# Kernel tuning notes

Hardware: AMD Instinct MI355X
Metric: run time of the kernel (lower is better)

## Reference

```python
"""One inference step (prompt group + sample group) of a hybrid decoder layer stack.

Per layer (pre-RMSNorm, plain residual adds):
  h = RMSNorm(x)
  one combined input projection h @ w_in -> [q | k | v | conv value | conv gate]
    head groups 0..11 (768 wide): dilated sliding-window attention, every head runs the
      three (window, dilation) branches (128,1), (512,4), (2048,16) over causally gathered
      strided keys (distances 0, d, 2d, ..., window), T5 relative-position bias, branch
      outputs combined weighted by their softmax denominators
    channel group (256 wide): Conformer convolution module (GLU -> causal depthwise conv
      width 31 -> LayerNorm over channels -> swish)
  concat over head groups -> one output projection (its conv slice is the module's
    final pointwise projection)
  x += CrossAttn(RMSNorm(x), memory K/V)   (4 heads, head dim 256, 256 memory tokens)
  x += SwiGLU(RMSNorm(x))
final RMSNorm.

Inputs:
  x_prompt (BATCH, SEQ, D_MODEL), x_sample (DEC_BATCH, DEC_SEQ, D_MODEL),
  mem_prompt (BATCH, 256, D_MODEL),
  cache_win_k / cache_win_v (DEPTH, DEC_BATCH, min(2048, PAST_LEN), 12, 64)  last positions' keys/values
  cache_conv (DEPTH, DEC_BATCH, 30, 256)   last 30 post-GLU conv inputs
  cache_mem_k / cache_mem_v (DEPTH, DEC_BATCH, 256, 4, 256)   memory keys/values
  followed by the weights.
Returns the tuple
  (y_prompt (BATCH, SEQ, D_MODEL),
   y_sample (DEC_BATCH, DEC_SEQ, D_MODEL),
   prompt_win_k, prompt_win_v (DEPTH, BATCH, min(2048, SEQ), 12, 64),
   prompt_conv (DEPTH, BATCH, 30, 256),
   prompt_mem_k, prompt_mem_v (DEPTH, BATCH, 256, 4, 256),
   sample_win_k, sample_win_v (DEPTH, DEC_BATCH, min(2048, PAST_LEN), 12, 64)  updated buffers,
   sample_conv (DEPTH, DEC_BATCH, 30, 256)  updated buffer)
"""
import math
import jax, jax.numpy as jnp
from jax import lax

D_MODEL = 1024
BATCH = 4
SEQ = 8192
DEPTH = 1
DEC_BATCH = 32
DEC_SEQ = 8
PAST_LEN = 16384

HEAD_DIM = 64
N_ATT_HEADS = 12
ATT_WIDTH = N_ATT_HEADS * HEAD_DIM
CONV_WIDTH = D_MODEL - ATT_WIDTH
MIX_WIDTH = ATT_WIDTH + CONV_WIDTH
CONV_K = 31
DILATED_BRANCHES = ((128, 1), (512, 4), (2048, 16))
MAX_WINDOW = 2048
N_BUCKETS = 32
MAX_EXACT = N_BUCKETS // 2
MAX_DISTANCE = 2048
N_MEM = 256
X_HEADS = 4
X_HEAD_DIM = D_MODEL // X_HEADS
D_FF = -(-(8 * D_MODEL) // (3 * 256)) * 256
EPS = 1e-6
ATT_SCALE = HEAD_DIM ** -0.5
X_SCALE = X_HEAD_DIM ** -0.5


def rmsnorm(x, g):
    xf = x.astype(jnp.float32)
    xf = xf * lax.rsqrt(jnp.mean(xf * xf, axis=-1, keepdims=True) + EPS)
    return (xf * g.astype(jnp.float32)).astype(x.dtype)


def layernorm(x, g, b):
    xf = x.astype(jnp.float32)
    mu = jnp.mean(xf, axis=-1, keepdims=True)
    xc = xf - mu
    var = jnp.mean(xc * xc, axis=-1, keepdims=True)
    return (xc * lax.rsqrt(var + EPS) * g.astype(jnp.float32) + b.astype(jnp.float32)).astype(x.dtype)


def t5_bucket(dist):
    n = dist.astype(jnp.int32)
    nf = jnp.maximum(n, MAX_EXACT).astype(jnp.float32)
    large = MAX_EXACT + (jnp.log(nf / MAX_EXACT) / math.log(MAX_DISTANCE / MAX_EXACT)
                         * (N_BUCKETS - MAX_EXACT)).astype(jnp.int32)
    large = jnp.minimum(large, N_BUCKETS - 1)
    return jnp.where(n < MAX_EXACT, n, large)


def rel_bias(table, dist):
    return jnp.moveaxis(table[t5_bucket(dist)], -1, 0).astype(jnp.float32)


def masked_softmax_stats(s, valid):
    s = jnp.where(valid, s, -jnp.inf)
    m = jnp.max(s, axis=-1, keepdims=True)
    p = jnp.exp(s - m)
    den = jnp.sum(p, axis=-1, keepdims=True)
    return p / den, (m + jnp.log(den))[..., 0]


def combine_branches(outs, lses):
    lse = jnp.stack(lses, 0)
    w = jnp.exp(lse - jnp.max(lse, axis=0, keepdims=True))
    w = w / jnp.sum(w, axis=0, keepdims=True)
    o = jnp.sum(w[..., None] * jnp.stack(outs, 0).astype(jnp.float32), axis=0)
    return o.astype(outs[0].dtype)


def dilated_branch_prompt(q, k, v, table, dilation, steps):
    S, H, hd = q.shape
    L = S // dilation
    nb = -(-L // steps)
    Lp = nb * steps

    def to_blocks(t):
        t = t.reshape(L, dilation, H, hd).transpose(1, 0, 2, 3)
        t = jnp.pad(t, ((0, 0), (0, Lp - L), (0, 0), (0, 0)))
        return t.reshape(dilation, nb, steps, H, hd)

    def with_prev(t):
        prev = jnp.pad(t[:, :-1], ((0, 0), (1, 0), (0, 0), (0, 0), (0, 0)))
        return jnp.concatenate([prev, t], axis=2)

    qb = to_blocks(q)
    kk = with_prev(to_blocks(k))
    vv = with_prev(to_blocks(v))
    qi = jnp.arange(steps)[:, None]
    kj = jnp.arange(2 * steps)[None, :]
    sub_dist = steps + qi - kj
    band = (sub_dist >= 0) & (sub_dist <= steps)
    blk = jnp.arange(nb)[:, None, None]
    valid = band[None] & (blk * steps + kj[None] - steps >= 0)
    bias = rel_bias(table, dilation * jnp.maximum(sub_dist, 0))
    s = jnp.einsum('gnqhd,gnkhd->gnhqk', qb, kk).astype(jnp.float32) * ATT_SCALE + bias[None, None]
    p, lse = masked_softmax_stats(s, valid[None, :, None])
    o = jnp.einsum('gnhqk,gnkhd->gnqhd', p.astype(v.dtype), vv)
    o = o.reshape(dilation, Lp, H, hd)[:, :L].transpose(1, 0, 2, 3).reshape(S, H, hd)
    lse = lse.transpose(0, 1, 3, 2).reshape(dilation, Lp, H)[:, :L].transpose(1, 0, 2).reshape(S, H)
    return o, lse


def dilated_attention_prompt(q, k, v, table):
    def one(args):
        qs, ks, vs = args
        outs, lses = [], []
        for window, dil in DILATED_BRANCHES:
            o, l = dilated_branch_prompt(qs, ks, vs, table, dil, window // dil)
            outs.append(o)
            lses.append(l)
        return combine_branches(outs, lses)
    return lax.map(one, (q, k, v))


def dilated_attention_sample(q, kc, vc, table, buf_len):
    T = q.shape[1]
    outs, lses = [], []
    for window, dil in DILATED_BRANCHES:
        steps = window // dil
        i = jnp.arange(T)[:, None]
        j = jnp.arange(steps + 1)
        idx = buf_len + i - j[None, :] * dil
        valid = idx >= 0
        idxc = jnp.maximum(idx, 0)
        kg = kc[:, idxc]
        vg = vc[:, idxc]
        bias = rel_bias(table, j * dil)
        s = jnp.einsum('bthd,btjhd->bhtj', q, kg).astype(jnp.float32) * ATT_SCALE + bias[None, :, None, :]
        p, lse = masked_softmax_stats(s, valid[None, None])
        outs.append(jnp.einsum('bhtj,btjhd->bthd', p.astype(vc.dtype), vg))
        lses.append(lse.transpose(0, 2, 1))
    return combine_branches(outs, lses)


def mixer_inputs(h, w_in):
    N, T, _ = h.shape
    q, k, v, a, g = jnp.split(h @ w_in, [ATT_WIDTH, 2 * ATT_WIDTH, 3 * ATT_WIDTH,
                                         3 * ATT_WIDTH + CONV_WIDTH], axis=-1)
    shp = (N, T, N_ATT_HEADS, HEAD_DIM)
    u = a * jax.nn.sigmoid(g)
    return q.reshape(shp), k.reshape(shp), v.reshape(shp), u


def causal_dwconv(u_full, conv_w, conv_b):
    y = lax.conv_general_dilated(u_full, conv_w[:, None, :].astype(u_full.dtype), window_strides=(1,),
                                 padding='VALID', dimension_numbers=('NWC', 'WIO', 'NWC'),
                                 feature_group_count=CONV_WIDTH)
    return y + conv_b


def mixer_outputs(att, u_full, conv_w, conv_b, ln_g, ln_b, w_out):
    N, T = att.shape[:2]
    c = jax.nn.silu(layernorm(causal_dwconv(u_full, conv_w, conv_b), ln_g, ln_b))
    return jnp.concatenate([att.reshape(N, T, ATT_WIDTH), c], axis=-1) @ w_out


def mem_kv(mem, g, w_k, w_v):
    N, M, _ = mem.shape
    m = rmsnorm(mem, g)
    return ((m @ w_k).reshape(N, M, X_HEADS, X_HEAD_DIM),
            (m @ w_v).reshape(N, M, X_HEADS, X_HEAD_DIM))


def cross_attend(h, mk, mv, w_q, w_o):
    N, T, _ = h.shape
    q = (h @ w_q).reshape(N, T, X_HEADS, X_HEAD_DIM)
    s = jnp.einsum('bthd,bmhd->bhtm', q, mk).astype(jnp.float32) * X_SCALE
    p = jax.nn.softmax(s, axis=-1).astype(mv.dtype)
    o = jnp.einsum('bhtm,bmhd->bthd', p, mv).reshape(N, T, X_HEADS * X_HEAD_DIM)
    return o @ w_o


def swiglu(h, w_gate, w_up, w_down):
    return (jax.nn.silu(h @ w_gate) * (h @ w_up)) @ w_down


def setup_inputs(seed: int = 0) -> dict:
    key = jax.random.key(seed)
    ks = jax.random.split(key, 32)
    f32 = jnp.float32
    buf_len = min(MAX_WINDOW, PAST_LEN)

    def nrm(k, shape, scale=1.0):
        return jax.random.normal(k, shape, f32) * scale

    def gain(k, shape):
        return 1.0 + 0.05 * jax.random.normal(k, shape, f32)

    return {
        'x_prompt': nrm(ks[0], (BATCH, SEQ, D_MODEL)),
        'x_sample': nrm(ks[1], (DEC_BATCH, DEC_SEQ, D_MODEL)),
        'mem_prompt': nrm(ks[2], (BATCH, N_MEM, D_MODEL)),
        'cache_win_k': nrm(ks[3], (DEPTH, DEC_BATCH, buf_len, N_ATT_HEADS, HEAD_DIM)),
        'cache_win_v': nrm(ks[4], (DEPTH, DEC_BATCH, buf_len, N_ATT_HEADS, HEAD_DIM)),
        'cache_conv': nrm(ks[5], (DEPTH, DEC_BATCH, CONV_K - 1, CONV_WIDTH), 0.5),
        'cache_mem_k': nrm(ks[6], (DEPTH, DEC_BATCH, N_MEM, X_HEADS, X_HEAD_DIM)),
        'cache_mem_v': nrm(ks[7], (DEPTH, DEC_BATCH, N_MEM, X_HEADS, X_HEAD_DIM)),
        'rpb_table': nrm(ks[8], (N_BUCKETS, N_ATT_HEADS), 0.5),
        'norm_mix_g': gain(ks[9], (DEPTH, D_MODEL)),
        'w_in': nrm(ks[10], (DEPTH, D_MODEL, 3 * ATT_WIDTH + 2 * CONV_WIDTH), D_MODEL ** -0.5),
        'conv_w': nrm(ks[11], (DEPTH, CONV_K, CONV_WIDTH), CONV_K ** -0.5),
        'conv_b': nrm(ks[12], (DEPTH, CONV_WIDTH), 0.02),
        'conv_ln_g': gain(ks[13], (DEPTH, CONV_WIDTH)),
        'conv_ln_b': nrm(ks[14], (DEPTH, CONV_WIDTH), 0.02),
        'w_out': nrm(ks[15], (DEPTH, MIX_WIDTH, D_MODEL), MIX_WIDTH ** -0.5),
        'norm_x_g': gain(ks[16], (DEPTH, D_MODEL)),
        'norm_mem_g': gain(ks[17], (DEPTH, D_MODEL)),
        'w_xq': nrm(ks[18], (DEPTH, D_MODEL, X_HEADS * X_HEAD_DIM), D_MODEL ** -0.5),
        'w_xk': nrm(ks[19], (DEPTH, D_MODEL, X_HEADS * X_HEAD_DIM), D_MODEL ** -0.5),
        'w_xv': nrm(ks[20], (DEPTH, D_MODEL, X_HEADS * X_HEAD_DIM), D_MODEL ** -0.5),
        'w_xo': nrm(ks[21], (DEPTH, X_HEADS * X_HEAD_DIM, D_MODEL), (X_HEADS * X_HEAD_DIM) ** -0.5),
        'norm_ffn_g': gain(ks[22], (DEPTH, D_MODEL)),
        'w_ffn_gate': nrm(ks[23], (DEPTH, D_MODEL, D_FF), D_MODEL ** -0.5),
        'w_ffn_up': nrm(ks[24], (DEPTH, D_MODEL, D_FF), D_MODEL ** -0.5),
        'w_ffn_down': nrm(ks[25], (DEPTH, D_FF, D_MODEL), D_FF ** -0.5),
        'norm_final_g': gain(ks[26], (D_MODEL,)),
    }


def reference(x_prompt, x_sample, mem_prompt, cache_win_k, cache_win_v, cache_conv,
              cache_mem_k, cache_mem_v, rpb_table, norm_mix_g, w_in, conv_w, conv_b,
              conv_ln_g, conv_ln_b, w_out, norm_x_g, norm_mem_g, w_xq, w_xk, w_xv, w_xo,
              norm_ffn_g, w_ffn_gate, w_ffn_up, w_ffn_down, norm_final_g):
    buf_len = cache_win_k.shape[2]
    keep_p = min(MAX_WINDOW, x_prompt.shape[1])
    xp, xs = x_prompt, x_sample
    p_wk, p_wv, p_conv, p_mk, p_mv = [], [], [], [], []
    s_wk, s_wv, s_conv = [], [], []
    for l in range(DEPTH):
        q, k, v, u = mixer_inputs(rmsnorm(xp, norm_mix_g[l]), w_in[l])
        att = dilated_attention_prompt(q, k, v, rpb_table)
        u_full = jnp.pad(u, ((0, 0), (CONV_K - 1, 0), (0, 0)))
        xp = xp + mixer_outputs(att, u_full, conv_w[l], conv_b[l], conv_ln_g[l], conv_ln_b[l], w_out[l])
        p_wk.append(k[:, -keep_p:])
        p_wv.append(v[:, -keep_p:])
        p_conv.append(u_full[:, -(CONV_K - 1):])
        mk, mv = mem_kv(mem_prompt, norm_mem_g[l], w_xk[l], w_xv[l])
        p_mk.append(mk)
        p_mv.append(mv)
        xp = xp + cross_attend(rmsnorm(xp, norm_x_g[l]), mk, mv, w_xq[l], w_xo[l])
        xp = xp + swiglu(rmsnorm(xp, norm_ffn_g[l]), w_ffn_gate[l], w_ffn_up[l], w_ffn_down[l])

        q, k, v, u = mixer_inputs(rmsnorm(xs, norm_mix_g[l]), w_in[l])
        kc = jnp.concatenate([cache_win_k[l].astype(k.dtype), k], axis=1)
        vc = jnp.concatenate([cache_win_v[l].astype(v.dtype), v], axis=1)
        att = dilated_attention_sample(q, kc, vc, rpb_table, buf_len)
        u_full = jnp.concatenate([cache_conv[l].astype(u.dtype), u], axis=1)
        xs = xs + mixer_outputs(att, u_full, conv_w[l], conv_b[l], conv_ln_g[l], conv_ln_b[l], w_out[l])
        s_wk.append(kc[:, -buf_len:])
        s_wv.append(vc[:, -buf_len:])
        s_conv.append(u_full[:, -(CONV_K - 1):])
        xs = xs + cross_attend(rmsnorm(xs, norm_x_g[l]), cache_mem_k[l], cache_mem_v[l], w_xq[l], w_xo[l])
        xs = xs + swiglu(rmsnorm(xs, norm_ffn_g[l]), w_ffn_gate[l], w_ffn_up[l], w_ffn_down[l])

    y_prompt = rmsnorm(xp, norm_final_g)
    y_sample = rmsnorm(xs, norm_final_g)
    return (y_prompt, y_sample,
            jnp.stack(p_wk), jnp.stack(p_wv), jnp.stack(p_conv), jnp.stack(p_mk), jnp.stack(p_mv),
            jnp.stack(s_wk), jnp.stack(s_wv), jnp.stack(s_conv))
```

## Files before the change

### kernel.hip

```cpp
#include <hip/hip_runtime.h>
#include <hip/hip_cooperative_groups.h>
#include <cstdio>
#include <cstdint>
namespace cg = cooperative_groups;

#ifndef MK_COOP
#define MK_COOP 1
#endif

#define LAS __attribute__((address_space(3)))
typedef unsigned short bf16_t;
typedef short bf16x8 __attribute__((ext_vector_type(8)));
typedef short s16x4 __attribute__((ext_vector_type(4)));
typedef float f32x2 __attribute__((ext_vector_type(2)));
typedef float f32x4 __attribute__((ext_vector_type(4)));
typedef float f32x16 __attribute__((ext_vector_type(16)));
typedef unsigned u32x2 __attribute__((ext_vector_type(2)));
typedef unsigned u32x4 __attribute__((ext_vector_type(4)));
typedef __bf16 bf16x2_t __attribute__((ext_vector_type(2)));

__device__ __forceinline__ unsigned pkbf(float lo, float hi) { f32x2 v = {lo, hi}; bf16x2_t b = __builtin_convertvector(v, bf16x2_t); return __builtin_bit_cast(unsigned, b); }
__device__ __forceinline__ float bf_lo(unsigned w) { return __uint_as_float(w << 16); }
__device__ __forceinline__ float bf_hi(unsigned w) { return __uint_as_float(w & 0xffff0000u); }
__device__ __forceinline__ int fresh_lane() { int t = __builtin_amdgcn_mbcnt_hi(~0u, __builtin_amdgcn_mbcnt_lo(~0u, 0u)); asm volatile("" : "+v"(t)); return t; }
__device__ __forceinline__ float fast_exp2(float x) { return __builtin_amdgcn_exp2f(x); }
__device__ __forceinline__ float fast_rcp(float x) { return __builtin_amdgcn_rcpf(x); }

constexpr int DM = 1024, NBATCH = 4, SEQ = 8192, MP = NBATCH * SEQ;
constexpr int NSEQ = 32, TS = 8, MSMP = NSEQ * TS;
constexpr int MTOK = MP + MSMP;
constexpr int NMEM = 256, MMEM = NBATCH * NMEM;
constexpr int MALL = MTOK + MMEM;
constexpr int AW = 768, CWD = 256, NIN = 2816, DFF = 2816, NH = 12, HD = 64;
constexpr int WBUF = 2048;
constexpr float EPS = 1e-6f;
constexpr float LOG2E = 1.4426950408889634f;
constexpr float QSCALE = 0.125f * LOG2E;
constexpr float XQSCALE = 0.0625f * LOG2E;

constexpr size_t OFF_Y = 0;
constexpr size_t OFF_PWK = 33816576, OFF_PWV = 40108032, OFF_PCONV = 46399488, OFF_PMK = 46430208, OFF_PMV = 47478784;
constexpr size_t OFF_SWK = 48527360, OFF_SWV = 98859008, OFF_SCONV = 149190656, OUT_TOTAL = 149436416;

constexpr size_t MiB = 1u << 20;
constexpr size_t WS_CTL = 0, CTL_ZERO_BYTES = 65536;
constexpr size_t WS_WALL = 2 * MiB;
constexpr size_t WS_WOUT = 12 * MiB, WS_WXQ = 14 * MiB, WS_WXO = 16 * MiB;
constexpr size_t WS_WGU = 18 * MiB;
constexpr size_t WS_WDN = 30 * MiB;
constexpr size_t WS_XN = 36 * MiB;
constexpr size_t WS_QB = 104 * MiB, WS_KB = 154 * MiB, WS_VB = 204 * MiB;
constexpr size_t WS_U = 254 * MiB;
constexpr size_t WS_OP = 288 * MiB;
constexpr size_t OP_STRIDE = (size_t)MTOK * AW;
constexpr size_t WS_LSE = 434 * MiB;
constexpr size_t LSE_STRIDE = (size_t)MTOK * NH;
constexpr size_t WS_ATT = 440 * MiB;
constexpr size_t WS_X1 = 506 * MiB;
constexpr size_t WS_SSQ = 636 * MiB;
constexpr size_t SSQ_STRIDE = (size_t)MTOK * 16;
constexpr size_t WS_MKB = 644 * MiB, WS_MVT = 646 * MiB;
constexpr size_t WS_LSUM = 648 * MiB;
constexpr size_t WS_XQ = 353 * MiB;
constexpr size_t WS_PB = 652 * MiB;
constexpr size_t WS_XO = 288 * MiB;
constexpr size_t WS_H = 104 * MiB;
constexpr size_t WS_TABG = 651 * MiB;
constexpr size_t WS_SLOT = 650 * MiB;
constexpr size_t WS_END = 716 * MiB;

namespace pg8 {
constexpr int BM = 256, BK = 64, HALF = 128, HTB = HALF * BK * 2, STAGE_BYTES = 8 * HTB, NXCD = 8, WGM = 8;
__host__ __device__ __forceinline__ int lds_byte(int r, int c) { const int st = (r >> 4) * 2 + (c >> 5), rr = r & 15, cc = c & 31, ob = rr * 64 + cc * 2; return st * 1024 + (ob ^ (((ob >> 9) & 1) << 5)); }
__host__ __device__ __forceinline__ void stage_rc(int b, int& R, int& C) { const int st = b / 1024, sb = b % 1024, swz = sb ^ (((sb >> 9) & 1) << 5); R = (st >> 1) * 16 + swz / 64; C = (st & 1) * 32 + (swz % 64) / 2; }
__host__ __device__ __forceinline__ int perm32(int rho) { const int n = rho >> 4, i = rho & 15; return 8 * (i >> 2) + 4 * n + (i & 3); }

struct Unit { int pm, pn, kind; };
struct Cfg { int K, lda, ldb; };

template <class Epi, class Sched, bool ALIGN_EPI>
__device__ __forceinline__ void gemm_phase(LAS unsigned char* lds, const Cfg g, const Sched& S, const Epi& E, const int wid) {
    const int lane = fresh_lane(), tid = wid * 64 + lane, wr = wid >> 2, wc = wid & 3, fr = lane & 15, fq = lane >> 4;
    const int K = g.K, nt = K / BK;
    unsigned voffA[2], voffB[2];
#pragma unroll
    for (int i = 0; i < 2; ++i) { int R, C; stage_rc(tid * 16 + i * 8192, R, C); const int Rb = (R & ~31) + perm32(R & 31);
        voffA[i] = (unsigned)(R * g.lda + C) * 2u; voffB[i] = (unsigned)(Rb * g.ldb + C) * 2u; }
    const size_t kstep = (size_t)(BK * 2);
    const size_t hA = (size_t)HALF * g.lda * 2, hB = (size_t)HALF * g.ldb * 2;
    const unsigned ldsw = (unsigned)wid * 1024u;
    const int aoff = lds_byte(wr * 64 + fr, fq * 8), boff = lds_byte(wc * 32 + fr, fq * 8);
#define PG8_SA(b, h) (((b) * 2 + (h)) * HTB)
#define PG8_SB(b, h) ((4 + (b) * 2 + (h)) * HTB)
#define PG8_STAGE(bufoff, gbase, voff) do { _Pragma("unroll") for (int _i = 0; _i < 2; ++_i) \
        __builtin_amdgcn_global_load_lds((const unsigned*)((const char*)(gbase) + (voff)[_i]), (LAS unsigned*)(lds + (bufoff) + ldsw + _i * 8192), 16, 0, 0); } while (0)
#define PG8_LDA(dst, b, h) do { _Pragma("unroll") for (int m = 0; m < 4; ++m) _Pragma("unroll") for (int k = 0; k < 2; ++k) dst[m][k] = *(const LAS bf16x8*)(lds + PG8_SA(b, h) + aoff + m * 2048 + k * 1024); } while (0)
#define PG8_LDB(dst, b, h) do { _Pragma("unroll") for (int n = 0; n < 2; ++n) _Pragma("unroll") for (int k = 0; k < 2; ++k) dst[n][k] = *(const LAS bf16x8*)(lds + PG8_SB(b, h) + boff + n * 2048 + k * 1024); } while (0)
#define PG8_MMA(ai, bj, At, Bt) do { __builtin_amdgcn_s_setprio(1); _Pragma("unroll") for (int m = 0; m < 4; ++m) _Pragma("unroll") for (int n = 0; n < 2; ++n) _Pragma("unroll") for (int k = 0; k < 2; ++k) \
        acc[ai][bj][m][n] = __builtin_amdgcn_mfma_f32_16x16x32_bf16(Bt[n][k], At[m][k], acc[ai][bj][m][n], 0, 0, 0); __builtin_amdgcn_s_setprio(0); } while (0)
#define PG8_WAIT_V(n) asm volatile("s_waitcnt vmcnt(" #n ")" ::: "memory")
#define PG8_WAIT_L(n) asm volatile("s_waitcnt lgkmcnt(" #n ")" ::: "memory")
#define PG8_BAR __builtin_amdgcn_s_barrier()
#define PG8_SCHED __builtin_amdgcn_sched_barrier(0)
    Unit cur, nxt; int ui = 0;
    if (!S.next(0, cur)) return;
    f32x4 acc[2][2][4][2];
    E.init(acc, cur, wr, wc, fr, fq);
    bf16x8 At[4][2], B0[2][2], B1[2][2];
    const char* cA = S.aptr(cur); const char* cB = S.bptr(cur);
    PG8_STAGE(PG8_SB(0, 0), cB, voffB); PG8_STAGE(PG8_SB(0, 1), cB + hB, voffB); PG8_STAGE(PG8_SA(0, 0), cA, voffA); PG8_STAGE(PG8_SA(0, 1), cA + hA, voffA);
    if (wr == 1) PG8_BAR;
    PG8_WAIT_V(2); PG8_BAR;
    PG8_STAGE(PG8_SB(1, 0), cB + kstep, voffB); PG8_STAGE(PG8_SA(1, 0), cA + kstep, voffA); PG8_STAGE(PG8_SB(1, 1), cB + hB + kstep, voffB);
    PG8_WAIT_V(6); PG8_BAR;
    for (;;) {
        const bool has_next = S.next(ui + 1, nxt);
        const char* nA = has_next ? S.aptr(nxt) : cA; const char* nB = has_next ? S.bptr(nxt) : cB;
#pragma unroll 1
        for (int t = 0; t < nt; t += 2) {
            const bool last = (t == nt - 2);
            const char* a1 = cA + (size_t)(t + 1) * kstep;
            const char* a2 = last ? nA : cA + (size_t)(t + 2) * kstep; const char* b2 = last ? nB : cB + (size_t)(t + 2) * kstep;
            const char* a3 = a2 + kstep; const char* b3 = b2 + kstep;
            PG8_LDB(B0, 0, 0); PG8_LDB(B1, 0, 1); PG8_SCHED; PG8_LDA(At, 0, 0); PG8_STAGE(PG8_SA(1, 1), a1 + hA, voffA);
            PG8_WAIT_V(8); PG8_WAIT_L(0); PG8_BAR; PG8_MMA(0, 0, At, B0); PG8_MMA(0, 1, At, B1); PG8_BAR; PG8_SCHED;
            PG8_LDA(At, 0, 1); PG8_STAGE(PG8_SB(0, 0), b2, voffB); PG8_STAGE(PG8_SB(0, 1), b2 + hB, voffB); PG8_STAGE(PG8_SA(0, 0), a2, voffA);
            PG8_WAIT_V(8); PG8_WAIT_L(0); PG8_BAR; PG8_MMA(1, 0, At, B0); PG8_MMA(1, 1, At, B1); PG8_BAR; PG8_SCHED;
            PG8_LDB(B0, 1, 0); PG8_LDB(B1, 1, 1); PG8_SCHED; PG8_LDA(At, 1, 0); PG8_STAGE(PG8_SA(0, 1), a2 + hA, voffA);
            PG8_WAIT_V(8); PG8_WAIT_L(0); PG8_BAR; PG8_MMA(0, 0, At, B0); PG8_MMA(0, 1, At, B1); PG8_BAR; PG8_SCHED;
            PG8_LDA(At, 1, 1); PG8_STAGE(PG8_SB(1, 0), b3, voffB); PG8_STAGE(PG8_SB(1, 1), b3 + hB, voffB); PG8_STAGE(PG8_SA(1, 0), a3, voffA);
            PG8_WAIT_V(8); PG8_WAIT_L(0); PG8_BAR; PG8_MMA(1, 0, At, B0); PG8_MMA(1, 1, At, B1); PG8_BAR; PG8_SCHED;
        }
        if constexpr (ALIGN_EPI) { if (wr == 0) PG8_BAR; }
        E(acc, cur, wr, wc, fr, fq);
        if (!has_next) break;
        E.init(acc, nxt, wr, wc, fr, fq);
        cur = nxt; cA = nA; cB = nB; ++ui;
        if constexpr (ALIGN_EPI) { if (wr == 1) PG8_BAR; }
    }
    PG8_WAIT_V(0);
    if constexpr (!ALIGN_EPI) { if (wr == 0) PG8_BAR; }
    PG8_BAR;
#undef PG8_SA
#undef PG8_SB
#undef PG8_STAGE
#undef PG8_LDA
#undef PG8_LDB
#undef PG8_MMA
#undef PG8_WAIT_V
#undef PG8_WAIT_L
#undef PG8_BAR
#undef PG8_SCHED
}

__device__ __forceinline__ void swz_tile(int L, int nM, int nN, int& pm, int& pn) {
    const int nwg = nM * nN; int wgid = L;
    { const int q = nwg / NXCD, r = nwg % NXCD, xcd = wgid % NXCD, off = wgid / NXCD; wgid = (xcd < r ? xcd * (q + 1) : r * (q + 1) + (xcd - r) * q) + off; }
    const int nig = WGM * nN, gid = wgid / nig, fm = gid * WGM, gsz = (nM - fm) < WGM ? (nM - fm) : WGM;
    pm = fm + ((wgid % nig) % gsz); pn = (wgid % nig) / gsz;
}
struct SchedGrid {
    int nM, nN, G, c; const char* A; const char* B; size_t tA, tB;
    __device__ __forceinline__ bool next(int i, Unit& u) const { const long L = (long)i * G + c; if (L >= (long)nM * nN) return false; swz_tile((int)L, nM, nN, u.pm, u.pn); u.kind = 0; return true; }
    __device__ __forceinline__ const char* aptr(const Unit& u) const { return A + (size_t)u.pm * tA; }
    __device__ __forceinline__ const char* bptr(const Unit& u) const { return B + (size_t)u.pn * tB; }
};
struct SchedMem {
    int c; const char* XN; const char* W;
    static constexpr size_t TS_ = (size_t)256 * 1024 * 2;
    __device__ __forceinline__ bool next(int i, Unit& u) const {
        if (i > 0 || c < 0 || c >= 48) return false;
        if (c < 32) { u.pm = 129 + (c >> 3); u.pn = 11 + (c & 7); u.kind = 1; } else { const int f = c - 32; u.pm = f >> 2; u.pn = f & 3; u.kind = 2; }
        return true;
    }
    __device__ __forceinline__ const char* aptr(const Unit& u) const { return u.kind == 2 ? W + (size_t)(15 + u.pm) * TS_ : XN + (size_t)u.pm * TS_; }
    __device__ __forceinline__ const char* bptr(const Unit& u) const { return u.kind == 2 ? XN + (size_t)(129 + u.pn) * TS_ : W + (size_t)u.pn * TS_; }
};
struct SchedX {
    int G, c; const char* A; const char* B; int bmode;
    __device__ __forceinline__ bool next(int i, Unit& u) const { const long L = (long)i * G + c; if (L >= 512) return false; u.pm = (int)L >> 2; u.pn = (int)L & 3; u.kind = 0; return true; }
    __device__ __forceinline__ const char* aptr(const Unit& u) const { return A + ((size_t)u.pm * 256 * 1024 + (size_t)u.pn * 256) * 2; }
    __device__ __forceinline__ const char* bptr(const Unit& u) const { const int b = u.pm >> 5; return bmode == 0 ? B + ((size_t)b * 256 * 1024 + (size_t)u.pn * 256) * 2 : B + ((size_t)u.pn * 256 * 1024 + (size_t)b * 256) * 2; }
};

struct SchedPanel {
    int G, vcu; const char* A; const char* B; size_t tA, tB;
    __device__ __forceinline__ bool next(int i, Unit& u) const { const int L = i * G + vcu; if (L >= 516) return false; u.pm = L >> 2; u.pn = L & 3; u.kind = 0; return true; }
    __device__ __forceinline__ const char* aptr(const Unit& u) const { return A + (size_t)u.pm * tA; }
    __device__ __forceinline__ const char* bptr(const Unit& u) const { return B + (size_t)u.pn * tB; }
};
struct SchedXL {
    int nl, rk, xi, nx; const char* A; const char* B; size_t tA, tB; int skip128;
    __device__ __forceinline__ bool next(int i, Unit& u) const { const int Lx = i * nl + rk, pm = xi + nx * (Lx >> 2); if (pm >= 129 || (skip128 && pm == 128)) return false; u.pm = pm; u.pn = Lx & 3; u.kind = 0; return true; }
    __device__ __forceinline__ const char* aptr(const Unit& u) const { return A + (size_t)u.pm * tA; }
    __device__ __forceinline__ const char* bptr(const Unit& u) const { return B + (size_t)u.pn * tB; }
};
struct SchedOne {
    int pm, pn; const char* A; const char* B; size_t tA, tB;
    __device__ __forceinline__ bool next(int i, Unit& u) const { if (i > 0) return false; u.pm = pm; u.pn = pn; u.kind = 0; return true; }
    __device__ __forceinline__ const char* aptr(const Unit& u) const { return A + (size_t)u.pm * tA; }
    __device__ __forceinline__ const char* bptr(const Unit& u) const { return B + (size_t)u.pn * tB; }
};
struct SchedXL22 {
    int nl, rk, xi, nx; const char* A; const char* B; size_t tA, tB;
    __device__ __forceinline__ bool next(int i, Unit& u) const { const int Lx = i * nl + rk, q = Lx / 22, pm = xi + nx * q; if (pm >= 129) return false; u.pm = pm; u.pn = Lx - q * 22; u.kind = 0; return true; }
    __device__ __forceinline__ const char* aptr(const Unit& u) const { return A + (size_t)u.pm * tA; }
    __device__ __forceinline__ const char* bptr(const Unit& u) const { return B + (size_t)u.pn * tB; }
};
struct SchedXLs {
    int nl, rk, xi, nx; const char* A; const char* B; int bmode;
    __device__ __forceinline__ bool next(int i, Unit& u) const {
        int idx = 0;
#pragma unroll 1
        for (int j = 0; j < 16; ++j) { const int Lx = j * nl + rk, pm = xi + nx * (Lx >> 2); if (pm >= 129) break; if (pm == 128) continue;
            if (idx == i) { u.pm = pm; u.pn = Lx & 3; u.kind = 0; return true; } ++idx; }
        return false;
    }
    __device__ __forceinline__ const char* aptr(const Unit& u) const { return A + ((size_t)u.pm * 256 * 1024 + (size_t)u.pn * 256) * 2; }
    __device__ __forceinline__ const char* bptr(const Unit& u) const { const int b = u.pm >> 5; return bmode == 0 ? B + ((size_t)b * 256 * 1024 + (size_t)u.pn * 256) * 2 : B + ((size_t)u.pn * 256 * 1024 + (size_t)b * 256) * 2; }
};
struct SchedXs {
    int G, c; const char* A; const char* B; int bmode;
    __device__ __forceinline__ bool next(int i, Unit& u) const {
        int idx = 0;
#pragma unroll
        for (int j = 0; j < 3; ++j) { const int L = j * G + c; if (L >= 516) break; int pm, pn; swz_tile(L, 129, 4, pm, pn); if (pm == 128) continue;
            if (idx == i) { u.pm = pm; u.pn = pn; u.kind = 0; return true; } ++idx; }
        return false;
    }
    __device__ __forceinline__ const char* aptr(const Unit& u) const { return A + ((size_t)u.pm * 256 * 1024 + (size_t)u.pn * 256) * 2; }
    __device__ __forceinline__ const char* bptr(const Unit& u) const { const int b = u.pm >> 5; return bmode == 0 ? B + ((size_t)b * 256 * 1024 + (size_t)u.pn * 256) * 2 : B + ((size_t)u.pn * 256 * 1024 + (size_t)b * 256) * 2; }
};

#define EPI_ARGS const f32x4 (&acc)[2][2][4][2], const Unit& u, int wr, int wc, int fr, int fq
#define EPI_ZERO_INIT __device__ __forceinline__ void init(f32x4 (&acc)[2][2][4][2], const Unit&, int, int, int, int) const { \
    _Pragma("unroll") for (int a = 0; a < 2; ++a) _Pragma("unroll") for (int b = 0; b < 2; ++b) _Pragma("unroll") for (int m = 0; m < 4; ++m) _Pragma("unroll") for (int n = 0; n < 2; ++n) acc[a][b][m][n] = (f32x4){0.f, 0.f, 0.f, 0.f}; }
struct EpiIn {
    unsigned char* ws; float* out;
    EPI_ZERO_INIT
    __device__ __forceinline__ void operator()(EPI_ARGS) const {
        const int lr0 = wr * 64 + fr, lc0 = wc * 32 + 8 * fq;
        const int pm = u.pm, pn = u.pn;
        const bool smp = (pm == 128);
#ifdef P1_NO_QKV
        if (false) {
#else
        if (pn < 9) {
#endif
            const int sec = pn / 3, cb = (pn - sec * 3) * 256 + lc0;
            bf16_t* dst = (bf16_t*)(ws + (sec == 0 ? WS_QB : (sec == 1 ? WS_KB : WS_VB)));
            const float sc = sec == 0 ? QSCALE : 1.f;
#pragma unroll
            for (int ai = 0; ai < 2; ++ai)
#pragma unroll
                for (int m = 0; m < 4; ++m) {
                    bf16_t* rowp = dst + ((size_t)pm * 256 + lr0 + 128 * ai + 16 * m) * AW + cb;
#pragma unroll
                    for (int bj = 0; bj < 2; ++bj) {
                        const f32x4 v0 = acc[ai][bj][m][0] * sc, v1 = acc[ai][bj][m][1] * sc;
                        u32x4 w; w.x = pkbf(v0[0], v0[1]); w.y = pkbf(v0[2], v0[3]); w.z = pkbf(v1[0], v1[1]); w.w = pkbf(v1[2], v1[3]);
                        __builtin_nontemporal_store(w, (u32x4*)(rowp + bj * 128));
                    }
                }
            if (sec > 0 && (smp || (pm & 31) >= 24)) {
                float* fb; size_t sa, sm;
                if (smp) { fb = out + (sec == 1 ? OFF_SWK : OFF_SWV) + ((size_t)(8 * wr + (fr >> 3)) * WBUF + (WBUF - TS) + (fr & 7)) * AW + cb; sa = (size_t)16 * WBUF * AW; sm = (size_t)2 * WBUF * AW; }
                else { fb = out + (sec == 1 ? OFF_PWK : OFF_PWV) + ((size_t)(pm >> 5) * WBUF + ((pm & 31) - 24) * 256 + lr0) * AW + cb; sa = (size_t)128 * AW; sm = (size_t)16 * AW; }
#pragma unroll
                for (int ai = 0; ai < 2; ++ai)
#pragma unroll
                    for (int m = 0; m < 4; ++m)
#pragma unroll
                        for (int bj = 0; bj < 2; ++bj) { float* fp = fb + ai * sa + m * sm + bj * 128; __builtin_nontemporal_store(acc[ai][bj][m][0], (f32x4*)fp); __builtin_nontemporal_store(acc[ai][bj][m][1], (f32x4*)(fp + 4)); }
            }
#ifdef P1_NO_GLU
        } else if (false) {
#else
        } else {
#endif
            const int c0 = (pn - 9) * 128 + lc0;
            float* U = (float*)(ws + WS_U);
#pragma unroll
            for (int ai = 0; ai < 2; ++ai)
#pragma unroll
                for (int m = 0; m < 4; ++m) {
                    const size_t grow = (size_t)pm * 256 + lr0 + 128 * ai + 16 * m;
#pragma unroll
                    for (int n = 0; n < 2; ++n) {
                        const f32x4 a = acc[ai][0][m][n], gg = acc[ai][1][m][n]; f32x4 uu;
#pragma unroll
                        for (int e = 0; e < 4; ++e) uu[e] = a[e] * fast_rcp(1.f + fast_exp2(-gg[e] * LOG2E));
                        __builtin_nontemporal_store(uu, (f32x4*)(U + grow * CWD + c0 + 4 * n));
                    }
                }
            if (smp) {
                float* fb = out + OFF_SCONV + ((size_t)(8 * wr + (fr >> 3)) * 30 + 22 + (fr & 7)) * CWD + c0;
#pragma unroll
                for (int ai = 0; ai < 2; ++ai)
#pragma unroll
                    for (int m = 0; m < 4; ++m)
#pragma unroll
                        for (int n = 0; n < 2; ++n) {
                            const f32x4 a = acc[ai][0][m][n], gg = acc[ai][1][m][n]; f32x4 uu;
#pragma unroll
                            for (int e = 0; e < 4; ++e) uu[e] = a[e] * fast_rcp(1.f + fast_exp2(-gg[e] * LOG2E));
                            *(f32x4*)(fb + (size_t)(16 * ai + 2 * m) * 30 * CWD + 4 * n) = uu;
                        }
            } else if ((pm & 31) == 31 && wr == 1) {
#pragma unroll
                for (int m = 2; m < 4; ++m) {
                    const int lr = lr0 + 128 + 16 * m;
                    if (lr >= 226) {
                        float* fb = out + OFF_PCONV + ((size_t)(pm >> 5) * 30 + (lr - 226)) * CWD + c0;
#pragma unroll
                        for (int n = 0; n < 2; ++n) {
                            const f32x4 a = acc[1][0][m][n], gg = acc[1][1][m][n]; f32x4 uu;
#pragma unroll
                            for (int e = 0; e < 4; ++e) uu[e] = a[e] * fast_rcp(1.f + fast_exp2(-gg[e] * LOG2E));
                            *(f32x4*)(fb + 4 * n) = uu;
                        }
                    }
                }
            }
        }
    }
};
struct EpiMem {
    unsigned char* ws; float* out;
    EPI_ZERO_INIT
    __device__ __forceinline__ void operator()(EPI_ARGS) const {
        const int lr0 = wr * 64 + fr, lc0 = wc * 32 + 8 * fq;
        if (u.kind == 1) {
            const int sec = (u.pn - 11) >> 2, cb = ((u.pn - 11) & 3) * 256 + lc0;
            float* fo = out + (sec ? OFF_PMV : OFF_PMK); bf16_t* MKB = (bf16_t*)(ws + WS_MKB);
#pragma unroll
            for (int ai = 0; ai < 2; ++ai)
#pragma unroll
                for (int m = 0; m < 4; ++m) {
                    const size_t mr = (size_t)(u.pm - 129) * 256 + lr0 + 128 * ai + 16 * m;
#pragma unroll
                    for (int bj = 0; bj < 2; ++bj) {
                        const f32x4 v0 = acc[ai][bj][m][0], v1 = acc[ai][bj][m][1];
                        float* fp = fo + mr * 1024 + cb + bj * 128; *(f32x4*)fp = v0; *(f32x4*)(fp + 4) = v1;
                        if (sec == 0) { u32x4 w; w.x = pkbf(v0[0], v0[1]); w.y = pkbf(v0[2], v0[3]); w.z = pkbf(v1[0], v1[1]); w.w = pkbf(v1[2], v1[3]); *(u32x4*)(MKB + mr * 1024 + cb + bj * 128) = w; }
                    }
                }
        } else {
            bf16_t* MVT = (bf16_t*)(ws + WS_MVT);
#pragma unroll
            for (int ai = 0; ai < 2; ++ai)
#pragma unroll
                for (int m = 0; m < 4; ++m) {
                    const size_t nr = (size_t)u.pm * 256 + lr0 + 128 * ai + 16 * m;
#pragma unroll
                    for (int bj = 0; bj < 2; ++bj) {
                        const f32x4 v0 = acc[ai][bj][m][0], v1 = acc[ai][bj][m][1];
                        u32x4 w; w.x = pkbf(v0[0], v0[1]); w.y = pkbf(v0[2], v0[3]); w.z = pkbf(v1[0], v1[1]); w.w = pkbf(v1[2], v1[3]);
                        *(u32x4*)(MVT + nr * 1024 + u.pn * 256 + lc0 + bj * 128) = w;
                    }
                }
        }
    }
};
__device__ __forceinline__ void init_from_xn(f32x4 (&acc)[2][2][4][2], const bf16_t* XN, const float* g, const Unit& u, int wr, int wc, int fr, int fq) {
    const int lr0 = wr * 64 + fr, c0 = u.pn * 256 + wc * 32 + 8 * fq;
    f32x4 rg[2][2];
#pragma unroll
    for (int bj = 0; bj < 2; ++bj)
#pragma unroll
        for (int n = 0; n < 2; ++n) { const f32x4 gg = *(const f32x4*)(g + c0 + bj * 128 + 4 * n); rg[bj][n] = (f32x4){fast_rcp(gg[0]), fast_rcp(gg[1]), fast_rcp(gg[2]), fast_rcp(gg[3])}; }
#pragma unroll
    for (int ai = 0; ai < 2; ++ai)
#pragma unroll
        for (int m = 0; m < 4; ++m) {
            const unsigned ro = (unsigned)((u.pm * 256 + lr0 + 128 * ai + 16 * m) * DM + c0) * 2u;
#pragma unroll
            for (int bj = 0; bj < 2; ++bj) { const u32x4 w = *(const u32x4*)((const char*)XN + ro + bj * 256);
                acc[ai][bj][m][0] = (f32x4){bf_lo(w.x), bf_hi(w.x), bf_lo(w.y), bf_hi(w.y)} * rg[bj][0];
                acc[ai][bj][m][1] = (f32x4){bf_lo(w.z), bf_hi(w.z), bf_lo(w.w), bf_hi(w.w)} * rg[bj][1]; }
        }
}
template <bool RESX> struct EpiRes {
    const float* resP; const float* resS; const float* gp; bf16_t* XN; const float* g; float* SSQ;
    __device__ __forceinline__ void init(f32x4 (&acc)[2][2][4][2], const Unit& u, int wr, int wc, int fr, int fq) const {
        if (RESX) {
            const int lr0 = wr * 64 + fr, c0 = u.pn * 256 + wc * 32 + 8 * fq;
            const float* res = (u.pm == 128) ? resS - (size_t)MP * DM : resP;
#pragma unroll
            for (int ai = 0; ai < 2; ++ai)
#pragma unroll
                for (int m = 0; m < 4; ++m) {
                    const float* rp = res + ((size_t)u.pm * 256 + lr0 + 128 * ai + 16 * m) * DM + c0;
#pragma unroll
                    for (int bj = 0; bj < 2; ++bj) { acc[ai][bj][m][0] = *(const f32x4*)(rp + bj * 128); acc[ai][bj][m][1] = *(const f32x4*)(rp + bj * 128 + 4); }
                }
        } else init_from_xn(acc, XN, gp, u, wr, wc, fr, fq);
    }
    __device__ __forceinline__ void operator()(EPI_ARGS) const {
        const int lr0 = wr * 64 + fr, c0 = u.pn * 256 + wc * 32 + 8 * fq;
        f32x4 gv[2][2];
#pragma unroll
        for (int bj = 0; bj < 2; ++bj)
#pragma unroll
            for (int n = 0; n < 2; ++n) gv[bj][n] = *(const f32x4*)(g + c0 + bj * 128 + 4 * n);
#pragma unroll
        for (int ai = 0; ai < 2; ++ai)
#pragma unroll
            for (int m = 0; m < 4; ++m) {
                const size_t grow = (size_t)u.pm * 256 + lr0 + 128 * ai + 16 * m; const size_t off = grow * DM + c0;
                float ss = 0.f;
#pragma unroll
                for (int bj = 0; bj < 2; ++bj) {
                    f32x4 x0 = acc[ai][bj][m][0], x1 = acc[ai][bj][m][1];
                    ss += (x0[0] * x0[0] + x0[1] * x0[1]) + (x0[2] * x0[2] + x0[3] * x0[3]) + (x1[0] * x1[0] + x1[1] * x1[1]) + (x1[2] * x1[2] + x1[3] * x1[3]);
                    x0 = x0 * gv[bj][0]; x1 = x1 * gv[bj][1];
                    u32x4 w; w.x = pkbf(x0[0], x0[1]); w.y = pkbf(x0[2], x0[3]); w.z = pkbf(x1[0], x1[1]); w.w = pkbf(x1[2], x1[3]);
                    *(u32x4*)(XN + off + bj * 128) = w;
                }
                ss += __shfl_xor(ss, 16); ss += __shfl_xor(ss, 32);
                if (fq == 0) SSQ[grow * 16 + u.pn * 4 + wc] = ss;
            }
    }
};
struct EpiFinal {
    const bf16_t* XN; const float* gp; float* Y; const float* g; float* slots; unsigned* cnt; LAS float* xl; int wave;
    __device__ __forceinline__ void init(f32x4 (&acc)[2][2][4][2], const Unit& u, int wr, int wc, int fr, int fq) const { init_from_xn(acc, XN, gp, u, wr, wc, fr, fq); }
    __device__ __forceinline__ void operator()(EPI_ARGS) const {
        const int lr0 = wr * 64 + fr, c0 = u.pn * 256 + wc * 32 + 8 * fq;
        const int lane = fr + 16 * fq;
#pragma unroll
        for (int ai = 0; ai < 2; ++ai)
#pragma unroll
            for (int m = 0; m < 4; ++m) {
                float ss = 0.f;
#pragma unroll
                for (int bj = 0; bj < 2; ++bj)
#pragma unroll
                    for (int n = 0; n < 2; ++n) { const f32x4 x = acc[ai][bj][m][n]; ss += (x[0] * x[0] + x[1] * x[1]) + (x[2] * x[2] + x[3] * x[3]); }
                ss += __shfl_xor(ss, 16); ss += __shfl_xor(ss, 32);
                if (fq == 0) xl[(lr0 + 128 * ai + 16 * m) * 4 + wc] = ss;
            }
        asm volatile("s_waitcnt lgkmcnt(0)" ::: "memory"); __builtin_amdgcn_s_barrier(); asm volatile("" ::: "memory");
        const int row = wave * 32 + (lane & 31);
        if (lane < 32) { const f32x4 q4 = *(const LAS f32x4*)(xl + row * 4);
            __hip_atomic_store(slots + ((size_t)u.pm * 256 + row) * 4 + u.pn, (q4[0] + q4[1]) + (q4[2] + q4[3]), __ATOMIC_RELAXED, __HIP_MEMORY_SCOPE_AGENT); }
        asm volatile("s_waitcnt vmcnt(0)" ::: "memory");
        if (lane == 0) __hip_atomic_fetch_add(cnt + 64 * u.pm, 1u, __ATOMIC_RELAXED, __HIP_MEMORY_SCOPE_AGENT);
        if (wave == 0) {
            unsigned sp = 0;
            while ((unsigned)__builtin_amdgcn_readfirstlane(__hip_atomic_load(cnt + 64 * u.pm, __ATOMIC_RELAXED, __HIP_MEMORY_SCOPE_AGENT)) < 32u) { __builtin_amdgcn_s_sleep(2); if (++sp > (1u << 21)) break; }
            __builtin_amdgcn_fence(__ATOMIC_ACQUIRE, "agent");
        }
        asm volatile("s_waitcnt vmcnt(0) lgkmcnt(0)" ::: "memory"); __builtin_amdgcn_s_barrier(); asm volatile("" ::: "memory");
        if (lane < 32) { const float* sl = slots + ((size_t)u.pm * 256 + row) * 4; float t = 0.f;
#pragma unroll
            for (int k = 0; k < 4; ++k) t += __hip_atomic_load(sl + k, __ATOMIC_RELAXED, __HIP_MEMORY_SCOPE_AGENT);
            xl[1024 + row] = 1.0f / sqrtf(t * (1.0f / DM) + EPS); }
        asm volatile("s_waitcnt vmcnt(0) lgkmcnt(0)" ::: "memory"); __builtin_amdgcn_s_barrier(); asm volatile("" ::: "memory");
#pragma unroll
        for (int ai = 0; ai < 2; ++ai)
#pragma unroll
            for (int m = 0; m < 4; ++m) {
                const int lr = lr0 + 128 * ai + 16 * m; const float rs = xl[1024 + lr]; float* yp = Y + ((size_t)u.pm * 256 + lr) * DM + c0;
#pragma unroll
                for (int bj = 0; bj < 2; ++bj) { const f32x4 g0 = *(const f32x4*)(g + c0 + bj * 128), g1 = *(const f32x4*)(g + c0 + bj * 128 + 4);
                    *(f32x4*)(yp + bj * 128) = acc[ai][bj][m][0] * rs * g0; *(f32x4*)(yp + bj * 128 + 4) = acc[ai][bj][m][1] * rs * g1; }
                asm volatile("" ::: "memory");
            }
        asm volatile("s_waitcnt lgkmcnt(0)" ::: "memory"); __builtin_amdgcn_s_barrier(); asm volatile("" ::: "memory");
    }
};
__device__ __forceinline__ float row_rstd(const float* SSQ, size_t grow) {
    const f32x4* p = (const f32x4*)(SSQ + grow * 16); const f32x4 a = p[0], b = p[1], c = p[2], d = p[3];
    const float s = ((a[0] + a[1]) + (a[2] + a[3])) + ((b[0] + b[1]) + (b[2] + b[3])) + ((c[0] + c[1]) + (c[2] + c[3])) + ((d[0] + d[1]) + (d[2] + d[3]));
    return 1.0f / sqrtf(s * (1.0f / DM) + EPS);
}
__device__ __forceinline__ void rows_rstd8(const float* SSQ, size_t row0, int fq, float (&rs)[2][4]) {
    f32x4 pre[2][4];
#pragma unroll
    for (int ai = 0; ai < 2; ++ai)
#pragma unroll
        for (int m = 0; m < 4; ++m) pre[ai][m] = *(const f32x4*)(SSQ + (row0 + 128 * ai + 16 * m) * 16 + fq * 4);
    __builtin_amdgcn_sched_barrier(0);
#pragma unroll
    for (int ai = 0; ai < 2; ++ai)
#pragma unroll
        for (int m = 0; m < 4; ++m) { float sq = (pre[ai][m][0] + pre[ai][m][1]) + (pre[ai][m][2] + pre[ai][m][3]); sq += __shfl_xor(sq, 16); sq += __shfl_xor(sq, 32);
            rs[ai][m] = 1.0f / sqrtf(sq * (1.0f / DM) + EPS); }
}
struct EpiScale {
    bf16_t* O; const float* SSQ; float sc;
    EPI_ZERO_INIT
    __device__ __forceinline__ void operator()(EPI_ARGS) const {
        const int lr0 = wr * 64 + fr, c0 = u.pn * 256 + wc * 32 + 8 * fq;
        float rsv[2][4]; rows_rstd8(SSQ, (size_t)u.pm * 256 + lr0, fq, rsv);
#pragma unroll
        for (int ai = 0; ai < 2; ++ai)
#pragma unroll
            for (int m = 0; m < 4; ++m) {
                const size_t grow = (size_t)u.pm * 256 + lr0 + 128 * ai + 16 * m; const float rs = rsv[ai][m] * sc;
#pragma unroll
                for (int bj = 0; bj < 2; ++bj) {
                    const f32x4 v0 = acc[ai][bj][m][0] * rs, v1 = acc[ai][bj][m][1] * rs;
                    u32x4 w; w.x = pkbf(v0[0], v0[1]); w.y = pkbf(v0[2], v0[3]); w.z = pkbf(v1[0], v1[1]); w.w = pkbf(v1[2], v1[3]);
                    *(u32x4*)(O + grow * DM + c0 + bj * 128) = w;
                }
            }
    }
};
struct EpiSwiGLU {
    bf16_t* H; const float* SSQ;
    EPI_ZERO_INIT
    __device__ __forceinline__ void operator()(EPI_ARGS) const {
        const int lr0 = wr * 64 + fr, c0 = u.pn * 128 + wc * 32 + 8 * fq;
        float rsv[2][4]; rows_rstd8(SSQ, (size_t)u.pm * 256 + lr0, fq, rsv);
#pragma unroll
        for (int ai = 0; ai < 2; ++ai)
#pragma unroll
            for (int m = 0; m < 4; ++m) {
                const size_t grow = (size_t)u.pm * 256 + lr0 + 128 * ai + 16 * m; const float rs = rsv[ai][m];
                float hv[8];
#pragma unroll
                for (int n = 0; n < 2; ++n)
#pragma unroll
                    for (int e = 0; e < 4; ++e) { const float gt = acc[ai][0][m][n][e] * rs, up = acc[ai][1][m][n][e] * rs; hv[4 * n + e] = gt * fast_rcp(1.f + fast_exp2(-gt * LOG2E)) * up; }
                u32x4 w; w.x = pkbf(hv[0], hv[1]); w.y = pkbf(hv[2], hv[3]); w.z = pkbf(hv[4], hv[5]); w.w = pkbf(hv[6], hv[7]);
                *(u32x4*)(H + grow * DFF + c0) = w;
            }
    }
};
struct EpiSoftmax {
    bf16_t* P; float* LSUM; LAS float* xch;
    EPI_ZERO_INIT
    __device__ __forceinline__ void operator()(EPI_ARGS) const {
        const int lr0 = wr * 64 + fr, c0 = u.pn * 256 + wc * 32 + 8 * fq;
#pragma unroll
        for (int ai = 0; ai < 2; ++ai)
#pragma unroll
            for (int m = 0; m < 4; ++m) {
                float v = -3.0e38f;
#pragma unroll
                for (int bj = 0; bj < 2; ++bj)
#pragma unroll
                    for (int n = 0; n < 2; ++n) { const f32x4 x = acc[ai][bj][m][n]; v = fmaxf(v, fmaxf(fmaxf(x[0], x[1]), fmaxf(x[2], x[3]))); }
                v = fmaxf(v, __shfl_xor(v, 16)); v = fmaxf(v, __shfl_xor(v, 32));
                if (fq == 0) xch[(lr0 + 128 * ai + 16 * m) * 4 + wc] = v;
            }
        asm volatile("s_waitcnt lgkmcnt(0)" ::: "memory"); __builtin_amdgcn_s_barrier(); asm volatile("" ::: "memory");
#pragma unroll
        for (int ai = 0; ai < 2; ++ai)
#pragma unroll
            for (int m = 0; m < 4; ++m) {
                const f32x4 q4 = *(const LAS f32x4*)(xch + (lr0 + 128 * ai + 16 * m) * 4); const float mx = fmaxf(fmaxf(q4[0], q4[1]), fmaxf(q4[2], q4[3]));
                const size_t grow = (size_t)u.pm * 256 + lr0 + 128 * ai + 16 * m; float ss = 0.f;
#pragma unroll
                for (int bj = 0; bj < 2; ++bj) {
                    f32x4 p0, p1;
#pragma unroll
                    for (int e = 0; e < 4; ++e) { p0[e] = fast_exp2(acc[ai][bj][m][0][e] - mx); p1[e] = fast_exp2(acc[ai][bj][m][1][e] - mx); }
                    ss += ((p0[0] + p0[1]) + (p0[2] + p0[3])) + ((p1[0] + p1[1]) + (p1[2] + p1[3]));
                    u32x4 w; w.x = pkbf(p0[0], p0[1]); w.y = pkbf(p0[2], p0[3]); w.z = pkbf(p1[0], p1[1]); w.w = pkbf(p1[2], p1[3]);
                    *(u32x4*)(P + grow * DM + c0 + bj * 128) = w;
                }
                ss += __shfl_xor(ss, 16); ss += __shfl_xor(ss, 32);
                if (fq == 0) LSUM[grow * 16 + u.pn * 4 + wc] = ss;
                asm volatile("" ::: "memory"); __builtin_amdgcn_sched_barrier(0);
            }
    }
};
struct EpiPV {
    bf16_t* O; const float* LSUM;
    EPI_ZERO_INIT
    __device__ __forceinline__ void operator()(EPI_ARGS) const {
        const int lr0 = wr * 64 + fr, c0 = u.pn * 256 + wc * 32 + 8 * fq;
        f32x4 pre[2][4];
#pragma unroll
        for (int ai = 0; ai < 2; ++ai)
#pragma unroll
            for (int m = 0; m < 4; ++m) pre[ai][m] = *(const f32x4*)(LSUM + ((size_t)u.pm * 256 + lr0 + 128 * ai + 16 * m) * 16 + u.pn * 4);
        __builtin_amdgcn_sched_barrier(0);
#pragma unroll
        for (int ai = 0; ai < 2; ++ai)
#pragma unroll
            for (int m = 0; m < 4; ++m) {
                const size_t grow = (size_t)u.pm * 256 + lr0 + 128 * ai + 16 * m;
                const f32x4 l4 = pre[ai][m]; const float rs = 1.0f / ((l4[0] + l4[1]) + (l4[2] + l4[3]));
#pragma unroll
                for (int bj = 0; bj < 2; ++bj) {
                    const f32x4 v0 = acc[ai][bj][m][0] * rs, v1 = acc[ai][bj][m][1] * rs;
                    u32x4 w; w.x = pkbf(v0[0], v0[1]); w.y = pkbf(v0[2], v0[3]); w.z = pkbf(v1[0], v1[1]); w.w = pkbf(v1[2], v1[3]);
                    *(u32x4*)(O + grow * DM + c0 + bj * 128) = w;
                }
            }
    }
};
}

#define XB_TMO      128
#define XB_XCNT(j)  (256  + 64 * (j))
#define XB_XSUB(j)  (1280 + 64 * (j))
#define XB_XGEN(j)  (2304 + 64 * (j))
#define XB_TOP      3328
#define XB_TOPGEN   3392
#define XCD_BAR_WORDS 3456
#define XB_SPIN_CAP (1u << 18)
__device__ __forceinline__ unsigned xb_ld(unsigned* p)              { return __hip_atomic_load(p, __ATOMIC_RELAXED, __HIP_MEMORY_SCOPE_AGENT); }
__device__ __forceinline__ unsigned xb_add(unsigned* p, unsigned v) { return __hip_atomic_fetch_add(p, v, __ATOMIC_RELAXED, __HIP_MEMORY_SCOPE_AGENT); }
__device__ __forceinline__ unsigned xb_xcc_id() { return (unsigned)__builtin_amdgcn_s_getreg((3 << 11) | 20) & 0xFu; }
#define XB_SPIN(cond, bar) do { unsigned _sp = 0; while (cond) { __builtin_amdgcn_s_sleep(1); \
    if ((++_sp & 255u) == 0u) { if (xb_ld(&(bar)[XB_TMO])) break; if (_sp > XB_SPIN_CAP) { atomicAdd(&(bar)[XB_TMO], 1u); break; } } } } while (0)
struct XcdBarrier { unsigned* bar; unsigned x; volatile LAS unsigned* st; };
__device__ __forceinline__ XcdBarrier xcd_barrier_post(unsigned* bar, volatile LAS unsigned* st) {
    XcdBarrier b; b.bar = bar; b.x = xb_xcc_id(); b.st = st;
    if (threadIdx.x == 0) st[3] = xb_add(&bar[XB_XCNT(b.x)], 1u);
    return b;
}
__device__ __forceinline__ void xcd_barrier_complete(unsigned* bar, unsigned x, unsigned& nloc, unsigned& nx, unsigned& xi) {
    const unsigned G = gridDim.x * gridDim.y * gridDim.z;
    unsigned sum, cnt, mine, sp = 0u;
    for (;;) {
        sum = 0u; cnt = 0u; mine = 0u; xi = 0u;
#pragma unroll
        for (unsigned j = 0; j < 16; ++j) { const unsigned c = xb_ld(&bar[XB_XCNT(j)]); sum += c; cnt += (c > 0u) ? 1u : 0u; mine = (j == x) ? c : mine; xi += (c > 0u && j < x) ? 1u : 0u; }
        if (sum == G) break;
        __builtin_amdgcn_s_sleep(1);
        if ((++sp & 255u) == 0u) { if (xb_ld(&bar[XB_TMO])) break; if (sp > XB_SPIN_CAP) { atomicAdd(&bar[XB_TMO], 1u); break; } }
    }
    nloc = mine > 0u ? mine : 1u; nx = cnt > 0u ? cnt : 1u;
}
__device__ __forceinline__ void xcd_barrier(const XcdBarrier& b) {
    asm volatile("s_waitcnt vmcnt(0)" ::: "memory");
    __syncthreads();
    if (threadIdx.x == 0) {
        unsigned* bar = b.bar;
        __builtin_amdgcn_s_waitcnt(0);
        unsigned nloc = b.st[0], nx = b.st[1];
        if (nloc == 0u) { unsigned xi; xcd_barrier_complete(bar, b.x, nloc, nx, xi); b.st[0] = nloc; b.st[1] = nx; b.st[2] = xi; }
        const unsigned old = xb_add(&bar[XB_XSUB(b.x)], 1u);
        const unsigned gen = old / nloc;
        if (old + 1u == (gen + 1u) * nloc) {
            __builtin_amdgcn_fence(__ATOMIC_RELEASE, "agent");
            asm volatile("s_waitcnt vmcnt(0)" ::: "memory");
            const unsigned og = xb_add(&bar[XB_TOP], 1u);
            const unsigned tg = og / nx;
            if (og + 1u == (tg + 1u) * nx) xb_add(&bar[XB_TOPGEN], 1u);
            else XB_SPIN(xb_ld(&bar[XB_TOPGEN]) == tg, bar);
            __builtin_amdgcn_fence(__ATOMIC_ACQUIRE, "agent");
            xb_add(&bar[XB_XGEN(b.x)], 1u);
            asm volatile("s_waitcnt vmcnt(0)" ::: "memory");
        } else {
            XB_SPIN(xb_ld(&bar[XB_XGEN(b.x)]) == gen, bar);
            __builtin_amdgcn_fence(__ATOMIC_ACQUIRE, "agent");
            asm volatile("s_waitcnt vmcnt(0)" ::: "memory");
        }
    }
    __syncthreads();
}

#define XL_SUB(j) (3584 + 64 * (j))
#define XL_GEN(j) (12416 + 64 * (j))
__device__ __forceinline__ void xl_barrier(const XcdBarrier& b) {
    asm volatile("s_waitcnt vmcnt(0)" ::: "memory");
    __syncthreads();
    if (threadIdx.x == 0) {
        unsigned* bar = b.bar; const unsigned nloc = b.st[0], xd = b.st[2] & 7u;
        const unsigned old = xb_add(&bar[XL_SUB(xd)], 1u), gen = old / nloc;
        if (old + 1u == (gen + 1u) * nloc) xb_add(&bar[XL_GEN(xd)], 1u);
        else XB_SPIN(xb_ld(&bar[XL_GEN(xd)]) == gen, bar);
        __builtin_amdgcn_fence(__ATOMIC_ACQUIRE, "agent");
        asm volatile("s_waitcnt vmcnt(0)" ::: "memory");
    }
    __syncthreads();
}

constexpr int RING_BYTES = 131072;
constexpr int XCH_OFF = RING_BYTES;
constexpr int MISC_OFF = RING_BYTES + 6144;
constexpr int LDS_BYTES = RING_BYTES + 8192;
constexpr int ATT_V_OFF = 0, ATT_WBUF = 12800, ATT_TAB_OFF = 8 * ATT_WBUF, ATT_CW_OFF = 65536;

struct Params {
    const float* in[27]; float* out; unsigned char* ws; int ph_lo, ph_hi, coop, pad;
};

__device__ __forceinline__ float wave_sum(float v) {
#pragma unroll
    for (int o = 1; o < 64; o <<= 1) v += __shfl_xor(v, o);
    return v;
}
__device__ __forceinline__ void transpose_item(const float* W, int K, int N, bf16_t* WT, int item, int mode, LAS float* scr, int lane) {
    const int nblk = N / 32, kb = item / nblk, nb = item % nblk, k0 = 64 * kb, n0 = 32 * nb;
    int r0 = n0;
    if (mode == 1) { if (n0 >= 2304) { const int isg = n0 >= 2560, cch = n0 - (isg ? 2560 : 2304); r0 = 2304 + (cch >> 7) * 256 + isg * 128 + (cch & 127); } }
    else if (mode == 2) r0 = (n0 >> 7) * 256 + (n0 & 127);
    else if (mode == 3) r0 = (n0 >> 7) * 256 + 128 + (n0 & 127);
    float wv[32];
#pragma unroll
    for (int i = 0; i < 32; ++i) wv[i] = W[(size_t)(k0 + 2 * i + (lane >> 5)) * N + n0 + (lane & 31)];
#pragma unroll
    for (int i = 0; i < 32; ++i) scr[(2 * i + (lane >> 5)) * 33 + (lane & 31)] = wv[i];
    asm volatile("s_waitcnt lgkmcnt(0)" ::: "memory");
    const int c = lane & 7;
#pragma unroll
    for (int j = 0; j < 4; ++j) { const int n = (lane >> 3) + 8 * j; const LAS float* s = scr + (8 * c) * 33 + n;
        u32x4 o; o.x = pkbf(s[0 * 33], s[1 * 33]); o.y = pkbf(s[2 * 33], s[3 * 33]); o.z = pkbf(s[4 * 33], s[5 * 33]); o.w = pkbf(s[6 * 33], s[7 * 33]);
        *(u32x4*)(WT + (size_t)(r0 + n) * K + k0 + 8 * c) = o; }
    asm volatile("s_waitcnt lgkmcnt(0)" ::: "memory");
}
template <int NR> __device__ __forceinline__ void rms_rows_bf16(const float* const (&xrow)[NR], const float* g, bf16_t* const (&orow)[NR], int lane) {
    f32x4 v[NR][4];
#pragma unroll
    for (int r = 0; r < NR; ++r)
#pragma unroll
        for (int j = 0; j < 4; ++j) v[r][j] = ((const f32x4*)xrow[r] + lane)[64 * j];
    const f32x4* gr = (const f32x4*)g + lane;
    f32x4 gg[4];
#pragma unroll
    for (int j = 0; j < 4; ++j) gg[j] = gr[64 * j];
#pragma unroll
    for (int r = 0; r < NR; ++r) {
        float s = 0.f;
#pragma unroll
        for (int j = 0; j < 4; ++j) s += (v[r][j][0] * v[r][j][0] + v[r][j][1] * v[r][j][1]) + (v[r][j][2] * v[r][j][2] + v[r][j][3] * v[r][j][3]);
        const float rstd = 1.0f / sqrtf(wave_sum(s) * (1.0f / DM) + EPS);
        u32x2* o8 = (u32x2*)orow[r] + lane;
#pragma unroll
        for (int j = 0; j < 4; ++j) { u32x2 w; w.x = pkbf(v[r][j][0] * rstd * gg[j][0], v[r][j][1] * rstd * gg[j][1]); w.y = pkbf(v[r][j][2] * rstd * gg[j][2], v[r][j][3] * rstd * gg[j][3]); o8[64 * j] = w; }
    }
}

namespace att {
__device__ __forceinline__ int crow(int r, int hi) { return (r & 3) + 8 * (r >> 2) + 4 * hi; }
struct Ctx {
    const bf16_t *QB, *KB, *VB; const float *CK, *CV;
    bf16_t* OP; float* LSE; bf16_t* ATT;
};
__device__ __forceinline__ bf16x8 ld8_bf16(const bf16_t* p) { return *(const bf16x8*)p; }
__device__ __forceinline__ bf16x8 ld8_f32(const float* p) {
    const f32x4 a = *(const f32x4*)p, b = *(const f32x4*)(p + 4); u32x4 w; w.x = pkbf(a[0], a[1]); w.y = pkbf(a[2], a[3]); w.z = pkbf(b[0], b[1]); w.w = pkbf(b[2], b[3]);
    return __builtin_bit_cast(bf16x8, w);
}
template <int MODE> __device__ __forceinline__ bf16x8 ld_kv(const bf16_t* B16, const float* C32, int bq, int h, int dil, int r, int idx, int doff, bool newrows) {
    if (MODE == 0) { const int ii = idx < 0 ? 0 : idx; return ld8_bf16(B16 + ((size_t)bq * SEQ + r + (size_t)dil * ii) * AW + h * HD + doff); }
    int p = r + dil * idx;
    if (!newrows) return ld8_f32(C32 + (((size_t)bq * WBUF + p) * NH + h) * HD + doff);
    p = p > (WBUF + TS - 1) ? (WBUF + TS - 1) : p;
    return ld8_bf16(B16 + ((size_t)MP + bq * TS + (p - WBUF)) * AW + h * HD + doff);
}
template <int MODE> __device__ __forceinline__ void ld_kv4(bf16x8 (&dst)[4], const bf16_t* B16, const float* C32, int bq, int h, int dil, int r, int idx0, int doff, bool newrows) {
    if (MODE == 1 && !newrows) {
        f32x4 raw[4][2];
#pragma unroll
        for (int i = 0; i < 4; ++i) { const float* p = C32 + (((size_t)bq * WBUF + (r + dil * (idx0 + 8 * i))) * NH + h) * HD + doff; raw[i][0] = *(const f32x4*)p; raw[i][1] = *(const f32x4*)(p + 4); }
        __builtin_amdgcn_sched_barrier(0);
#pragma unroll
        for (int i = 0; i < 4; ++i) { u32x4 w; w.x = pkbf(raw[i][0][0], raw[i][0][1]); w.y = pkbf(raw[i][0][2], raw[i][0][3]); w.z = pkbf(raw[i][1][0], raw[i][1][1]); w.w = pkbf(raw[i][1][2], raw[i][1][3]);
            dst[i] = __builtin_bit_cast(bf16x8, w); }
    } else {
#pragma unroll
        for (int i = 0; i < 4; ++i) dst[i] = ld_kv<MODE>(B16, C32, bq, h, dil, r, idx0 + 8 * i, doff, newrows);
    }
}
template <int MODE> __device__ __forceinline__ void wave_block(const Ctx& c, int bq, int h, int g, int dil, int r, int i0, int nq, const LAS float* tab, LAS unsigned char* wbuf) {
    const int lane = fresh_lane(), r32 = lane & 31, hi = lane >> 5;
    const int vkey = lane >> 3, vch = lane & 7;
    const bool qvalid = r32 < nq; const int qq = qvalid ? r32 : 0;
    size_t qtok;
    if (MODE == 0) qtok = (size_t)bq * SEQ + r + (size_t)dil * (i0 + qq);
    else qtok = (size_t)MP + bq * TS + (r + dil * (i0 + qq) - WBUF);
    LAS unsigned char* kb = wbuf; LAS unsigned char* vbuf = wbuf + 4608;
    bf16x8 qv[4];
#pragma unroll
    for (int i = 0; i < 4; ++i) { int qi = 8 * i + vkey; qi = qi < nq ? qi : 0;
        const size_t tk = (MODE == 0) ? (size_t)bq * SEQ + r + (size_t)dil * (i0 + qi) : (size_t)MP + bq * TS + (r + dil * (i0 + qi) - WBUF);
        qv[i] = ld8_bf16(c.QB + tk * AW + h * HD + vch * 8); }
    bf16x8 kr[5][4];
    constexpr int KA = (MODE == 0) ? 5 : 2;
#pragma unroll
    for (int s = 0; s < KA; ++s)
        ld_kv4<MODE>(kr[s], c.KB, c.CK, bq, h, dil, r, i0 - 128 + 32 * s + vkey, vch * 8, s == 4);
#pragma unroll
    for (int i = 0; i < 4; ++i) *(LAS bf16x8*)(kb + (8 * i + vkey) * 144 + vch * 16) = qv[i];
    bf16x8 qr[4];
#pragma unroll
    for (int d0 = 0; d0 < 4; ++d0) qr[d0] = *(const LAS bf16x8*)(kb + r32 * 144 + d0 * 32 + hi * 16);
    f32x16 S[5];
#pragma unroll
    for (int s = 0; s < 5; ++s) {
        if (MODE != 0 && s + KA < 5) {
            ld_kv4<MODE>(kr[s + KA], c.KB, c.CK, bq, h, dil, r, i0 - 128 + 32 * (s + KA) + vkey, vch * 8, s + KA == 4);
        }
#pragma unroll
        for (int i = 0; i < 4; ++i) *(LAS bf16x8*)(kb + (8 * i + vkey) * 144 + vch * 16) = kr[s][i];
        bf16x8 kf[4];
#pragma unroll
        for (int d0 = 0; d0 < 4; ++d0) kf[d0] = *(const LAS bf16x8*)(kb + r32 * 144 + d0 * 32 + hi * 16);
        f32x16 a = {};
#pragma unroll
        for (int d0 = 0; d0 < 4; ++d0) a = __builtin_amdgcn_mfma_f32_32x32x16_bf16(kf[d0], qr[d0], a, 0, 0, 0);
        S[s] = a;
        __builtin_amdgcn_sched_barrier(0);
    }
    bf16x8 vr[5][4];
#pragma unroll
    for (int s = 0; s < KA; ++s)
        ld_kv4<MODE>(vr[s], c.VB, c.CV, bq, h, dil, r, i0 - 128 + 32 * s + vkey, vch * 8, s == 4);
    __builtin_amdgcn_sched_barrier(0);
    const LAS float* tb = tab + 159 + r32 - 4 * hi;
#pragma unroll
    for (int s = 0; s < 5; ++s)
#pragma unroll
        for (int rr = 0; rr < 16; ++rr) S[s][rr] += tb[-(32 * s + (rr & 3) + 8 * (rr >> 2))];
    if (MODE == 0 && i0 < 128) {
#pragma unroll
        for (int s = 0; s < 5; ++s)
#pragma unroll
            for (int rr = 0; rr < 16; ++rr) if (i0 - 128 + 32 * s + crow(rr, hi) < 0) S[s][rr] = -1e30f;
    }
    float mx = -3.0e38f;
#pragma unroll
    for (int s = 0; s < 5; ++s)
#pragma unroll
        for (int rr = 0; rr < 16; ++rr) mx = fmaxf(mx, S[s][rr]);
    mx = fmaxf(mx, __shfl_xor(mx, 32));
    float l = 0.f;
#pragma unroll
    for (int s = 0; s < 5; ++s)
#pragma unroll
        for (int rr = 0; rr < 16; ++rr) { const float p = fast_exp2(S[s][rr] - mx); S[s][rr] = p; l += p; }
    l += __shfl_xor(l, 32);
    f32x16 o[2]; o[0] = (f32x16){}; o[1] = (f32x16){};
    const int vrd = (4 * hi + ((lane & 15) >> 2)) * 64 + ((lane >> 4) & 1) * 32 + (lane & 3) * 8;
    __builtin_amdgcn_sched_barrier(0);
#pragma unroll
    for (int s = 0; s < 5; ++s) {
        LAS unsigned char* vb = vbuf + (s & 1) * 4096;
#pragma unroll
        for (int i = 0; i < 4; ++i) *(LAS bf16x8*)(vb + (vch >> 2) * 2048 + (8 * i + vkey) * 64 + (vch & 3) * 16) = vr[s][i];
        if (MODE != 0 && s + KA < 5) {
            ld_kv4<MODE>(vr[s + KA], c.VB, c.CV, bq, h, dil, r, i0 - 128 + 32 * (s + KA) + vkey, vch * 8, s + KA == 4);
        }
#pragma unroll
        for (int sp = 0; sp < 2; ++sp) {
            u32x4 pw; pw.x = pkbf(S[s][8 * sp + 0], S[s][8 * sp + 1]); pw.y = pkbf(S[s][8 * sp + 2], S[s][8 * sp + 3]); pw.z = pkbf(S[s][8 * sp + 4], S[s][8 * sp + 5]); pw.w = pkbf(S[s][8 * sp + 6], S[s][8 * sp + 7]);
            const bf16x8 pf = __builtin_bit_cast(bf16x8, pw);
#pragma unroll
            for (int dt = 0; dt < 2; ++dt) {
                const s16x4 lo = __builtin_bit_cast(s16x4, __builtin_amdgcn_ds_read_tr16_b64_v4i16((LAS s16x4*)(vb + vrd + dt * 2048 + sp * 1024)));
                const s16x4 hh = __builtin_bit_cast(s16x4, __builtin_amdgcn_ds_read_tr16_b64_v4i16((LAS s16x4*)(vb + vrd + dt * 2048 + sp * 1024 + 512)));
                const bf16x8 vf = (bf16x8){lo[0], lo[1], lo[2], lo[3], hh[0], hh[1], hh[2], hh[3]};
                o[dt] = __builtin_amdgcn_mfma_f32_32x32x16_bf16(vf, pf, o[dt], 0, 0, 0);
            }
        }
        __builtin_amdgcn_sched_barrier(0);
    }
    {
        const float inv = 1.0f / l;
#pragma unroll
        for (int dt = 0; dt < 2; ++dt)
#pragma unroll
            for (int rg = 0; rg < 4; ++rg) { u32x2 w; w.x = pkbf(o[dt][4 * rg] * inv, o[dt][4 * rg + 1] * inv); w.y = pkbf(o[dt][4 * rg + 2] * inv, o[dt][4 * rg + 3] * inv);
                *(LAS u32x2*)(kb + r32 * 144 + (32 * dt + 8 * rg + 4 * hi) * 2) = w; }
        if (qvalid && hi == 0) c.LSE[(size_t)g * LSE_STRIDE + qtok * NH + h] = mx + __log2f(l);
#pragma unroll
        for (int i = 0; i < 4; ++i) { const int qi = 8 * i + vkey;
            if (qi < nq) {
                const size_t tk = (MODE == 0) ? (size_t)bq * SEQ + r + (size_t)dil * (i0 + qi) : (size_t)MP + bq * TS + (r + dil * (i0 + qi) - WBUF);
                *(u32x4*)(c.OP + (size_t)g * OP_STRIDE + tk * AW + h * HD + vch * 8) = *(const LAS u32x4*)(kb + qi * 144 + vch * 16);
            } }
    }
}
struct PDesc { int b, h, g, dil, r, i0; };
__device__ __forceinline__ unsigned ptok(const PDesc& d, int idx) { return (unsigned)(d.b * SEQ + d.r + d.dil * idx); }
__device__ __forceinline__ bf16x8 ld8_off(const bf16_t* base, unsigned byte_off) { return *(const bf16x8*)((const char*)base + byte_off); }
__device__ __forceinline__ void p_load_q(const Ctx& c, const PDesc& d, bf16x8 (&qv)[4], int vkey, int vch) {
    const unsigned o0 = (ptok(d, d.i0 + vkey) * AW + d.h * HD + vch * 8) * 2u, st = (unsigned)(8 * d.dil * AW * 2);
#pragma unroll
    for (int i = 0; i < 4; ++i) qv[i] = ld8_off(c.QB, o0 + i * st);
}
__device__ __forceinline__ void p_load_kv(const bf16_t* B, const PDesc& d, int s, bf16x8 (&x)[4], int vkey, int vch) {
    const unsigned cb = (unsigned)((d.b * SEQ + d.r) * AW + d.h * HD + vch * 8) * 2u, st = (unsigned)(d.dil * AW * 2);
#pragma unroll
    for (int i = 0; i < 4; ++i) { int idx = d.i0 - 128 + 32 * s + 8 * i + vkey; idx = idx < 0 ? 0 : idx; x[i] = ld8_off(B, cb + (unsigned)idx * st); }
}
__device__ __forceinline__ void pblock(const Ctx& c, const PDesc& cur, const PDesc& nxt, bool has_next, bf16x8 (&qv)[4], bf16x8 (&kr)[5][4], const LAS float* tabs, LAS unsigned char* wbuf) {
    const int lane = fresh_lane(), r32 = lane & 31, hi = lane >> 5, vkey = lane >> 3, vch = lane & 7;
    LAS unsigned char* vbuf = wbuf;
    LAS unsigned char* kb = wbuf + 8192;
    const int kwr = vkey * 128 + ((vch ^ (vkey & 7)) << 4);
    const int krd0 = r32 * 128, kx = r32 & 7;
    const int i0 = cur.i0;
#pragma unroll
    for (int i = 0; i < 4; ++i) *(LAS bf16x8*)(kb + (8 * i + vkey) * 144 + vch * 16) = qv[i];
    bf16x8 qr[4];
#pragma unroll
    for (int d0 = 0; d0 < 4; ++d0) qr[d0] = *(const LAS bf16x8*)(kb + r32 * 144 + d0 * 32 + hi * 16);
    f32x16 S[5];
    bf16x8 vr[5][4];
    p_load_kv(c.KB, cur, 2, kr[2], vkey, vch); p_load_kv(c.KB, cur, 3, kr[3], vkey, vch); p_load_kv(c.KB, cur, 4, kr[4], vkey, vch);
#pragma unroll
    for (int s = 0; s < 5; ++s) {
        LAS unsigned char* kp = vbuf + (s & 1) * 4096;
#pragma unroll
        for (int i = 0; i < 4; ++i) *(LAS bf16x8*)(kp + i * 1024 + kwr) = kr[s][i];
        if (s < 3) p_load_kv(c.VB, cur, s, vr[s], vkey, vch);
        bf16x8 kf[4];
#pragma unroll
        for (int d0 = 0; d0 < 4; ++d0) kf[d0] = *(const LAS bf16x8*)(kp + krd0 + (((2 * d0 + hi) ^ kx) << 4));
        f32x16 a = {};
#pragma unroll
        for (int d0 = 0; d0 < 4; ++d0) a = __builtin_amdgcn_mfma_f32_32x32x16_bf16(kf[d0], qr[d0], a, 0, 0, 0);
        S[s] = a;
    }
    __builtin_amdgcn_sched_barrier(0);
    const LAS float* tb = tabs + (cur.g * 12 + cur.h) * 192 + 159 + r32 - 4 * hi;
#pragma unroll
    for (int s = 0; s < 5; ++s)
#pragma unroll
        for (int rr = 0; rr < 16; ++rr) S[s][rr] += tb[-(32 * s + (rr & 3) + 8 * (rr >> 2))];
    if (i0 < 128) {
#pragma unroll
        for (int s = 0; s < 5; ++s)
#pragma unroll
            for (int rr = 0; rr < 16; ++rr) if (i0 - 128 + 32 * s + crow(rr, hi) < 0) S[s][rr] = -1e30f;
    }
    float mx = -3.0e38f;
#pragma unroll
    for (int s = 0; s < 5; ++s)
#pragma unroll
        for (int rr = 0; rr < 16; ++rr) mx = fmaxf(mx, S[s][rr]);
    mx = fmaxf(mx, __shfl_xor(mx, 32));
    float l = 0.f;
    bf16x8 pf[5][2];
#pragma unroll
    for (int s = 0; s < 5; ++s) {
#pragma unroll
        for (int rr = 0; rr < 16; ++rr) { const float p = fast_exp2(S[s][rr] - mx); S[s][rr] = p; l += p; }
#pragma unroll
        for (int sp = 0; sp < 2; ++sp) { u32x4 pw; pw.x = pkbf(S[s][8 * sp + 0], S[s][8 * sp + 1]); pw.y = pkbf(S[s][8 * sp + 2], S[s][8 * sp + 3]); pw.z = pkbf(S[s][8 * sp + 4], S[s][8 * sp + 5]); pw.w = pkbf(S[s][8 * sp + 6], S[s][8 * sp + 7]);
            pf[s][sp] = __builtin_bit_cast(bf16x8, pw); asm volatile("" : "+v"(pf[s][sp])); }
    }
    l += __shfl_xor(l, 32);
    __builtin_amdgcn_sched_barrier(0);
    p_load_kv(c.VB, cur, 3, vr[3], vkey, vch); p_load_kv(c.VB, cur, 4, vr[4], vkey, vch);
    f32x16 o[2]; o[0] = (f32x16){}; o[1] = (f32x16){};
    const int vrd = (4 * hi + ((lane & 15) >> 2)) * 64 + ((lane >> 4) & 1) * 32 + (lane & 3) * 8;
    __builtin_amdgcn_sched_barrier(0);
#pragma unroll
    for (int s = 0; s < 5; ++s) {
        LAS unsigned char* vb = vbuf + (s & 1) * 4096;
#pragma unroll
        for (int i = 0; i < 4; ++i) *(LAS bf16x8*)(vb + (vch >> 2) * 2048 + (8 * i + vkey) * 64 + (vch & 3) * 16) = vr[s][i];
        if (has_next && s < 2) p_load_kv(c.KB, nxt, s, kr[s], vkey, vch);
        if (has_next && s == 2) p_load_q(c, nxt, qv, vkey, vch);
#pragma unroll
        for (int sp = 0; sp < 2; ++sp)
#pragma unroll
            for (int dt = 0; dt < 2; ++dt) {
                const s16x4 lo = __builtin_bit_cast(s16x4, __builtin_amdgcn_ds_read_tr16_b64_v4i16((LAS s16x4*)(vb + vrd + dt * 2048 + sp * 1024)));
                const s16x4 hh = __builtin_bit_cast(s16x4, __builtin_amdgcn_ds_read_tr16_b64_v4i16((LAS s16x4*)(vb + vrd + dt * 2048 + sp * 1024 + 512)));
                const bf16x8 vf = (bf16x8){lo[0], lo[1], lo[2], lo[3], hh[0], hh[1], hh[2], hh[3]};
                o[dt] = __builtin_amdgcn_mfma_f32_32x32x16_bf16(vf, pf[s][sp], o[dt], 0, 0, 0);
            }
    }
    __builtin_amdgcn_sched_barrier(0);
    {
        const float inv = 1.0f / l;
#pragma unroll
        for (int dt = 0; dt < 2; ++dt)
#pragma unroll
            for (int rg = 0; rg < 4; ++rg) { u32x2 w; w.x = pkbf(o[dt][4 * rg] * inv, o[dt][4 * rg + 1] * inv); w.y = pkbf(o[dt][4 * rg + 2] * inv, o[dt][4 * rg + 3] * inv);
                *(LAS u32x2*)(kb + r32 * 144 + (32 * dt + 8 * rg + 4 * hi) * 2) = w; }
        if (hi == 0) c.LSE[(size_t)cur.g * LSE_STRIDE + (size_t)ptok(cur, i0 + r32) * NH + cur.h] = mx + __log2f(l);
#pragma unroll
        for (int i = 0; i < 4; ++i) { const int qi = 8 * i + vkey;
            *(u32x4*)(c.OP + (size_t)cur.g * OP_STRIDE + (size_t)ptok(cur, i0 + qi) * AW + cur.h * HD + vch * 8) = *(const LAS u32x4*)(kb + qi * 144 + vch * 16); }
    }
}
struct TDesc { int b, h, g, dil, r, j0; };
constexpr int TK_OFF = 0, TV_OFF = 49152, TB_OFF = 98304, TT_OFF = TB_OFF + 8 * 4608;
__device__ __forceinline__ void glds16(const void* sbase, unsigned voff, unsigned lds_dst) { unsigned keep;
    asm volatile("s_mov_b32 %0, m0\n\ts_mov_b32 m0, %3\n\ts_nop 4\n\tglobal_load_lds_dwordx4 %1, %2\n\ts_mov_b32 m0, %0" : "=&s"(keep) : "v"(voff), "s"(sbase), "s"(lds_dst) : "memory"); }
__device__ __forceinline__ void glds4(const void* sbase, unsigned voff, unsigned lds_dst) { unsigned keep;
    asm volatile("s_mov_b32 %0, m0\n\ts_mov_b32 m0, %3\n\ts_nop 4\n\tglobal_load_lds_dword %1, %2\n\ts_mov_b32 m0, %0" : "=&s"(keep) : "v"(voff), "s"(sbase), "s"(lds_dst) : "memory"); }
__device__ __forceinline__ void t_issue_tab(const float* tabg, const TDesc& d, LAS unsigned char* lds, int wave, int lane) {
    if (wave < 3) glds4(tabg, (unsigned)(((d.g * 12 + d.h) * 192 + wave * 64 + lane) * 4), (unsigned)__builtin_amdgcn_readfirstlane((int)((unsigned)(uintptr_t)lds + TT_OFF + wave * 256)));
}
__device__ __forceinline__ void t_issue_k(const Ctx& c, const TDesc& d, LAS unsigned char* lds, int wave, int lane) {
    const int rr = lane >> 3, ch = (lane & 7) ^ ((4 * (wave & 1) + (rr >> 1)) & 7);
    const unsigned cb = (unsigned)((d.b * SEQ + d.r) * AW + d.h * HD + ch * 8) * 2u, st = (unsigned)(d.dil * AW * 2);
    const unsigned l0 = (unsigned)(uintptr_t)lds + TK_OFF;
#pragma unroll
    for (int i = 0; i < 6; ++i) { const int e = wave + 8 * i; int idx = d.j0 - 128 + 8 * e + rr; idx = idx < 0 ? 0 : idx;
        glds16(c.KB, cb + (unsigned)idx * st, (unsigned)__builtin_amdgcn_readfirstlane((int)(l0 + e * 1024))); }
}
__device__ __forceinline__ void t_issue_v(const Ctx& c, const TDesc& d, LAS unsigned char* lds, int wave, int lane) {
    const int kq = lane >> 2, q4 = lane & 3;
    const unsigned cb = (unsigned)((d.b * SEQ + d.r) * AW + d.h * HD + q4 * 8) * 2u, st = (unsigned)(d.dil * AW * 2);
    const unsigned l0 = (unsigned)(uintptr_t)lds + TV_OFF;
#pragma unroll
    for (int i = 0; i < 6; ++i) { const int e = 6 * wave + i, hf = e / 24, e24 = e - hf * 24; int idx = d.j0 - 128 + 16 * e24 + kq; idx = idx < 0 ? 0 : idx;
        glds16(c.VB, cb + (unsigned)idx * st + (unsigned)hf * 64u, (unsigned)__builtin_amdgcn_readfirstlane((int)(l0 + e * 1024))); }
}
__device__ __forceinline__ void t_issue_q(const Ctx& c, const TDesc& d, LAS unsigned char* lds, int wave, int lane) {
    const int rr = lane >> 3, i0 = d.j0 + 32 * wave;
    const unsigned qo0 = ((unsigned)(d.b * SEQ + d.r + d.dil * (i0 + rr)) * AW + d.h * HD) * 2u, qst = (unsigned)(8 * d.dil * AW * 2);
    const unsigned l0 = (unsigned)(uintptr_t)lds + TB_OFF + wave * 4608;
#pragma unroll
    for (int i = 0; i < 4; ++i) { const int ch = (lane & 7) ^ ((4 * (i & 1) + (rr >> 1)) & 7);
        glds16(c.QB, qo0 + i * qst + ch * 16, (unsigned)__builtin_amdgcn_readfirstlane((int)(l0 + i * 1024))); }
}
struct TOut { f32x16 o[2]; float l, mx; };
__device__ __forceinline__ void* sgpr_ptr(const void* p) { const unsigned long long u = (unsigned long long)(uintptr_t)p;
    const unsigned lo = (unsigned)__builtin_amdgcn_readfirstlane((int)(unsigned)u), hi = (unsigned)__builtin_amdgcn_readfirstlane((int)(unsigned)(u >> 32));
    return (void*)(uintptr_t)(((unsigned long long)hi << 32) | lo); }
__device__ __forceinline__ void gst16(void* sbase, unsigned voff, u32x4 v) { asm volatile("s_nop 4\n\tglobal_store_dwordx4 %0, %1, %2\n\ts_nop 1" :: "v"(voff), "v"(v), "s"(sbase) : "memory"); }
__device__ __forceinline__ void gst4(void* sbase, unsigned voff, float v) { asm volatile("s_nop 4\n\tglobal_store_dword %0, %1, %2\n\ts_nop 1" :: "v"(voff), "v"(v), "s"(sbase) : "memory"); }
__device__ __forceinline__ void t_out1(const TOut& po, LAS unsigned char* kb, int r32, int hi) {
    const float inv = 1.0f / po.l;
#pragma unroll
    for (int dt = 0; dt < 2; ++dt)
#pragma unroll
        for (int rg = 0; rg < 4; ++rg) { u32x2 w; w.x = pkbf(po.o[dt][4 * rg] * inv, po.o[dt][4 * rg + 1] * inv); w.y = pkbf(po.o[dt][4 * rg + 2] * inv, po.o[dt][4 * rg + 3] * inv);
            *(LAS u32x2*)(kb + r32 * 144 + (32 * dt + 8 * rg + 4 * hi) * 2) = w; }
}
__device__ __forceinline__ void t_out2(const Ctx& c, const TDesc& d, const TOut& po, const LAS unsigned char* kb, int wave, int r32, int hi, int vkey, int vch, u32x4 (&ow)[4]) {
    const int i0 = d.j0 + 32 * wave;
#pragma unroll
    for (int i = 0; i < 4; ++i) ow[i] = *(const LAS u32x4*)(kb + (8 * i + vkey) * 144 + vch * 16);
    const unsigned tq = (unsigned)(d.b * SEQ + d.r + d.dil * (i0 + r32));
    if (hi == 0) gst4(sgpr_ptr(c.LSE + (size_t)d.g * LSE_STRIDE + d.h), tq * (unsigned)(NH * 4), po.mx + __log2f(po.l));
}
__device__ __forceinline__ void t_out3(const Ctx& c, const TDesc& d, int wave, int vkey, int vch, const u32x4 (&ow)[4]) {
    const int i0 = d.j0 + 32 * wave; void* ob = sgpr_ptr(c.OP + (size_t)d.g * OP_STRIDE + d.h * HD);
#pragma unroll
    for (int i = 0; i < 4; ++i) { const int qi = 8 * i + vkey; const unsigned tk = (unsigned)(d.b * SEQ + d.r + d.dil * (i0 + qi));
        gst16(ob, tk * (unsigned)(AW * 2) + (unsigned)(vch * 16), ow[i]); }
}
__device__ __forceinline__ void t_unit(const Ctx& c, const TDesc& prv, const TDesc& cur, const TDesc& nxt, bool has_next, const float* tabg, LAS unsigned char* lds, int wave, TOut& po) {
    const int lane = fresh_lane(), r32 = lane & 31, hi = lane >> 5, vkey = lane >> 3, vch = lane & 7;
    LAS unsigned char* qb = lds + TB_OFF + wave * 4608;
    const LAS float* tt = (const LAS float*)(lds + TT_OFF);
    const int i0 = cur.j0 + 32 * wave;
    asm volatile("s_waitcnt vmcnt(6) lgkmcnt(0)\n\ts_barrier" ::: "memory");
    const int kx = (r32 >> 1) & 7;
    bf16x8 qr[4];
#pragma unroll
    for (int d0 = 0; d0 < 4; ++d0) qr[d0] = *(const LAS bf16x8*)(qb + r32 * 128 + (((2 * d0 + hi) ^ kx) << 4));
    asm volatile("" ::: "memory");
    t_out1(po, qb, r32, hi);
    f32x16 S[5];
    const LAS float* tb = tt + 159 + r32 - 4 * hi;
    const LAS unsigned char* kt = lds + TK_OFF + (32 * wave + r32) * 128;
    float mx;
    {   bf16x8 kf[4];
#pragma unroll
        for (int d0 = 0; d0 < 4; ++d0) kf[d0] = *(const LAS bf16x8*)(kt + 4 * 4096 + (((2 * d0 + hi) ^ kx) << 4));
        f32x16 a = {};
#pragma unroll
        for (int d0 = 0; d0 < 4; ++d0) a = __builtin_amdgcn_mfma_f32_32x32x16_bf16(kf[d0], qr[d0], a, 0, 0, 0);
#pragma unroll
        for (int rr = 0; rr < 16; ++rr) a[rr] += tb[-(128 + (rr & 3) + 8 * (rr >> 2))];
        float m1 = fmaxf(fmaxf(a[0], a[1]), a[2]);
#pragma unroll
        for (int rr = 3; rr < 15; rr += 2) m1 = fmaxf(fmaxf(m1, a[rr]), a[rr + 1]);
        m1 = fmaxf(m1, a[15]);
        mx = fmaxf(m1, __shfl_xor(m1, 32));
        S[4] = a; }
    u32x4 ow[4];
    asm volatile("" ::: "memory");
    t_out2(c, prv, po, qb, wave, r32, hi, vkey, vch, ow);
#pragma unroll
    for (int s = 0; s < 4; s += 2) {
        bf16x8 kfa[4], kfb[4];
#pragma unroll
        for (int d0 = 0; d0 < 4; ++d0) { kfa[d0] = *(const LAS bf16x8*)(kt + s * 4096 + (((2 * d0 + hi) ^ kx) << 4)); kfb[d0] = *(const LAS bf16x8*)(kt + (s + 1) * 4096 + (((2 * d0 + hi) ^ kx) << 4)); }
        f32x16 a, b;
#pragma unroll
        for (int rr = 0; rr < 16; ++rr) { a[rr] = tb[-(32 * s + (rr & 3) + 8 * (rr >> 2))] - mx; b[rr] = tb[-(32 * (s + 1) + (rr & 3) + 8 * (rr >> 2))] - mx; }
#pragma unroll
        for (int d0 = 0; d0 < 4; ++d0) { a = __builtin_amdgcn_mfma_f32_32x32x16_bf16(kfa[d0], qr[d0], a, 0, 0, 0); b = __builtin_amdgcn_mfma_f32_32x32x16_bf16(kfb[d0], qr[d0], b, 0, 0, 0); }
        S[s] = a; S[s + 1] = b;
        if (s == 0) { asm volatile("" ::: "memory"); t_out3(c, prv, wave, vkey, vch, ow); }
    }
    asm volatile("s_waitcnt vmcnt(5) lgkmcnt(0)\n\ts_barrier" ::: "memory");
    if (has_next) { t_issue_tab(tabg, nxt, lds, wave, lane); t_issue_k(c, nxt, lds, wave, lane); t_issue_q(c, nxt, lds, wave, lane); }
    if (i0 < 128) {
#pragma unroll
        for (int s = 0; s < 5; ++s)
#pragma unroll
            for (int rr = 0; rr < 16; ++rr) if (i0 - 128 + 32 * s + crow(rr, hi) < 0) S[s][rr] = -1e30f;
    }
    bf16x8 pf[5][2];
#pragma unroll
    for (int s = 0; s < 5; ++s) {
#pragma unroll
        for (int rr = 0; rr < 16; ++rr) S[s][rr] = fast_exp2(s == 4 ? S[s][rr] - mx : S[s][rr]);
#pragma unroll
        for (int sp = 0; sp < 2; ++sp) { u32x4 pw; pw.x = pkbf(S[s][8 * sp + 0], S[s][8 * sp + 1]); pw.y = pkbf(S[s][8 * sp + 2], S[s][8 * sp + 3]); pw.z = pkbf(S[s][8 * sp + 4], S[s][8 * sp + 5]); pw.w = pkbf(S[s][8 * sp + 6], S[s][8 * sp + 7]);
            pf[s][sp] = __builtin_bit_cast(bf16x8, pw); asm volatile("" : "+v"(pf[s][sp])); }
    }
    f32x16 o[2]; o[0] = (f32x16){}; o[1] = (f32x16){};
    f32x16 ol = {};
    const bf16x8 ones = __builtin_bit_cast(bf16x8, (u32x4){0x3F803F80u, 0x3F803F80u, 0x3F803F80u, 0x3F803F80u});
    const LAS unsigned char* vt = lds + TV_OFF + (32 * wave + 4 * hi + ((lane & 15) >> 2)) * 64 + ((lane >> 4) & 1) * 32 + (lane & 3) * 8;
#pragma unroll
    for (int s = 0; s < 5; ++s)
#pragma unroll
        for (int sp = 0; sp < 2; ++sp)
#pragma unroll
            for (int dt = 0; dt < 2; ++dt) {
                const s16x4 lo = __builtin_bit_cast(s16x4, __builtin_amdgcn_ds_read_tr16_b64_v4i16((LAS s16x4*)(vt + dt * 24576 + s * 2048 + sp * 1024)));
                const s16x4 hh = __builtin_bit_cast(s16x4, __builtin_amdgcn_ds_read_tr16_b64_v4i16((LAS s16x4*)(vt + dt * 24576 + s * 2048 + sp * 1024 + 512)));
                const bf16x8 vf = (bf16x8){lo[0], lo[1], lo[2], lo[3], hh[0], hh[1], hh[2], hh[3]};
                o[dt] = __builtin_amdgcn_mfma_f32_32x32x16_bf16(vf, pf[s][sp], o[dt], 0, 0, 0);
                if (dt == 1) ol = __builtin_amdgcn_mfma_f32_32x32x16_bf16(ones, pf[s][sp], ol, 0, 0, 0);
            }
    const float l = ol[0];
    asm volatile("s_waitcnt lgkmcnt(0)\n\ts_barrier" ::: "memory");
    if (has_next) t_issue_v(c, nxt, lds, wave, lane);
    po.o[0] = o[0]; po.o[1] = o[1]; po.l = l; po.mx = mx;
}
__device__ __forceinline__ void t_flush(const Ctx& c, const TDesc& d, const TOut& po, LAS unsigned char* lds, int wave) {
    const int lane = fresh_lane(), r32 = lane & 31, hi = lane >> 5, vkey = lane >> 3, vch = lane & 7;
    LAS unsigned char* qb = lds + TB_OFF + wave * 4608;
    u32x4 ow[4];
    t_out1(po, qb, r32, hi); t_out2(c, d, po, qb, wave, r32, hi, vkey, vch, ow); t_out3(c, d, wave, vkey, vch, ow);
}
template <int NQ> __device__ __forceinline__ void sample_vblock(const Ctx& c, int n, int h, int g, int dil, int r, int i0, const LAS float* tab, LAS float* sbuf) {
    const int lane = fresh_lane(), sub = lane & 15, rgp = lane >> 4;
    constexpr int NT = (NQ + 3) / 4, NSA = 32 + NT;
    f32x4 q4[NQ];
#pragma unroll
    for (int qq = 0; qq < NQ; ++qq) { const size_t row = (size_t)MP + n * TS + (r + dil * (i0 + qq) - WBUF);
        const u32x2 w = *(const u32x2*)(c.QB + row * AW + h * HD + 4 * sub); q4[qq] = (f32x4){bf_lo(w.x), bf_hi(w.x), bf_lo(w.y), bf_hi(w.y)}; }
    const unsigned cbase = (unsigned)((((n * WBUF) + r + dil * (i0 - 128 + rgp)) * NH + h) * HD + 4 * sub) * 4u, cstep = (unsigned)(4 * dil * NH * HD * 4);
    auto new_row = [&](const bf16_t* B16, int tt) -> f32x4 { const int tc = tt < NQ ? tt : NQ - 1;
        const u32x2 w = *(const u32x2*)(B16 + ((size_t)MP + n * TS + (r + dil * (i0 + tc) - WBUF)) * AW + h * HD + 4 * sub);
        return (f32x4){bf_lo(w.x), bf_hi(w.x), bf_lo(w.y), bf_hi(w.y)}; };
    auto score = [&](const f32x4 kv, int kk) {
#pragma unroll
        for (int qq = 0; qq < NQ; ++qq) {
            float d = (kv[0] * q4[qq][0] + kv[1] * q4[qq][1]) + (kv[2] * q4[qq][2] + kv[3] * q4[qq][3]);
            d += __shfl_xor(d, 1); d += __shfl_xor(d, 2); d += __shfl_xor(d, 4); d += __shfl_xor(d, 8);
            if (sub == 0) sbuf[qq * 136 + kk] = (kk < 128 + NQ) ? d + tab[159 + qq - kk] : -1e30f;
        } };
    {   f32x4 nk[NT];
#pragma unroll
        for (int i = 0; i < NT; ++i) nk[i] = new_row(c.KB, 4 * i + rgp);
        {   f32x4 kv[32];
#pragma unroll
            for (int i = 0; i < 32; ++i) kv[i] = *(const f32x4*)((const char*)c.CK + cbase + (unsigned)i * cstep);
#pragma unroll
            for (int i = 0; i < 32; ++i) score(kv[i], 4 * i + rgp);
        }
#pragma unroll
        for (int i = 0; i < NT; ++i) score(nk[i], 128 + 4 * i + rgp);
    }
    asm volatile("s_waitcnt lgkmcnt(0)" ::: "memory");
    float lq[NQ], lse[NQ];
#pragma unroll
    for (int qq = 0; qq < NQ; ++qq) {
        float v[3]; float mx = -3.0e38f;
#pragma unroll
        for (int j = 0; j < 3; ++j) { const int kk = lane + 64 * j; v[j] = (kk < 4 * NSA) ? sbuf[qq * 136 + kk] : -1e30f; mx = fmaxf(mx, v[j]); }
#pragma unroll
        for (int o = 1; o < 64; o <<= 1) mx = fmaxf(mx, __shfl_xor(mx, o));
        float sm = 0.f;
#pragma unroll
        for (int j = 0; j < 3; ++j) { const int kk = lane + 64 * j; const float pv = fast_exp2(v[j] - mx); sm += pv; if (kk < 4 * NSA) sbuf[qq * 136 + kk] = pv; }
        sm = wave_sum(sm); lq[qq] = sm; lse[qq] = mx + __log2f(sm);
    }
    asm volatile("s_waitcnt lgkmcnt(0)" ::: "memory");
    f32x4 oa[NQ];
#pragma unroll
    for (int qq = 0; qq < NQ; ++qq) oa[qq] = (f32x4){0.f, 0.f, 0.f, 0.f};
    {   f32x4 nv[NT];
#pragma unroll
        for (int i = 0; i < NT; ++i) nv[i] = new_row(c.VB, 4 * i + rgp);
        {   f32x4 vv[32];
#pragma unroll
            for (int i = 0; i < 32; ++i) vv[i] = *(const f32x4*)((const char*)c.CV + cbase + (unsigned)i * cstep);
#pragma unroll
            for (int i = 0; i < 32; ++i) { const int kk = 4 * i + rgp;
#pragma unroll
                for (int qq = 0; qq < NQ; ++qq) { const float pv = sbuf[qq * 136 + kk]; oa[qq] += vv[i] * pv; } }
        }
#pragma unroll
        for (int i = 0; i < NT; ++i) { const int kk = 128 + 4 * i + rgp;
#pragma unroll
            for (int qq = 0; qq < NQ; ++qq) { const float pv = sbuf[qq * 136 + kk]; oa[qq] += nv[i] * pv; } }
    }
#pragma unroll
    for (int qq = 0; qq < NQ; ++qq) {
#pragma unroll
        for (int e = 0; e < 4; ++e) { float x = oa[qq][e]; x += __shfl_xor(x, 16); x += __shfl_xor(x, 32); oa[qq][e] = x; }
        const size_t tok = (size_t)MP + n * TS + (r + dil * (i0 + qq) - WBUF);
        if (rgp == 0) { const float inv = 1.0f / lq[qq]; u32x2 w; w.x = pkbf(oa[qq][0] * inv, oa[qq][1] * inv); w.y = pkbf(oa[qq][2] * inv, oa[qq][3] * inv);
            *(u32x2*)(c.OP + (size_t)g * OP_STRIDE + tok * AW + h * HD + 4 * sub) = w;
            if (sub == 0) c.LSE[(size_t)g * LSE_STRIDE + tok * NH + h] = lse[qq]; }
    }
    asm volatile("s_waitcnt lgkmcnt(0)" ::: "memory");
}
template <int NP> __device__ __forceinline__ void merge_pieces(const Ctx& c, size_t tok0, size_t tstride, int h, int piece) {
    float ls[NP][3]; u32x4 ov[NP][3];
#pragma unroll
    for (int q = 0; q < NP; ++q)
#pragma unroll
        for (int g = 0; g < 3; ++g) { const size_t tok = tok0 + q * tstride; ls[q][g] = c.LSE[(size_t)g * LSE_STRIDE + tok * NH + h]; ov[q][g] = *(const u32x4*)(c.OP + (size_t)g * OP_STRIDE + tok * AW + h * HD + piece * 8); }
#pragma unroll
    for (int q = 0; q < NP; ++q) {
        const float M = fmaxf(fmaxf(ls[q][0], ls[q][1]), ls[q][2]);
        float w0 = fast_exp2(ls[q][0] - M), w1 = fast_exp2(ls[q][1] - M), w2 = fast_exp2(ls[q][2] - M); const float inv = 1.0f / (w0 + w1 + w2); w0 *= inv; w1 *= inv; w2 *= inv;
        u32x4 o;
#pragma unroll
        for (int e = 0; e < 4; ++e) {
            const float lo = w0 * bf_lo(ov[q][0][e]) + w1 * bf_lo(ov[q][1][e]) + w2 * bf_lo(ov[q][2][e]);
            const float hi_ = w0 * bf_hi(ov[q][0][e]) + w1 * bf_hi(ov[q][1][e]) + w2 * bf_hi(ov[q][2][e]);
            o[e] = pkbf(lo, hi_);
        }
        *(u32x4*)(c.ATT + (tok0 + q * tstride) * DM + h * HD + piece * 8) = o;
    }
}
__device__ __forceinline__ void copy_slot(const float* ck, const float* cv, float* out, int sl, int lane) {
    const int sq = sl / 576, j0 = (sl - sq * 576) * 680, which = sq >> 5, n = sq & 31;
    const f32x4* src = (const f32x4*)((which ? cv : ck) + (size_t)n * WBUF * AW + (size_t)TS * AW) + j0 + lane;
    f32x4* dst = (f32x4*)(out + (which ? OFF_SWV : OFF_SWK) + (size_t)n * WBUF * AW) + j0 + lane;
    f32x4 v[11];
#pragma unroll
    for (int i = 0; i < 10; ++i) v[i] = __builtin_nontemporal_load(src + 64 * i);
    if (lane < 40) v[10] = __builtin_nontemporal_load(src + 640);
#pragma unroll
    for (int i = 0; i < 10; ++i) __builtin_nontemporal_store(v[i], dst + 64 * i);
    if (lane < 40) __builtin_nontemporal_store(v[10], dst + 640);
}
__device__ __forceinline__ void copy_range(const float* ck, const float* cv, float* out, unsigned first, unsigned count, int widx, int nw, int tid) {
    constexpr unsigned PER = (unsigned)(WBUF - TS) * AW / 4;
    const unsigned end = first + count;
    for (unsigned i0 = first + (unsigned)widx * 4096u + tid; i0 < end; i0 += (unsigned)nw * 4096u) {
        f32x4 v[8];
#pragma unroll
        for (int k = 0; k < 8; ++k) { const unsigned i = i0 + 512u * k; if (i < end) { const unsigned sq = i / PER, j = i - sq * PER, which = sq >> 5, n = sq & 31;
            v[k] = __builtin_nontemporal_load((const f32x4*)((which ? cv : ck) + (size_t)n * WBUF * AW + (size_t)TS * AW) + j); } }
#pragma unroll
        for (int k = 0; k < 8; ++k) { const unsigned i = i0 + 512u * k; if (i < end) { const unsigned sq = i / PER, j = i - sq * PER, which = sq >> 5, n = sq & 31;
            __builtin_nontemporal_store(v[k], (f32x4*)(out + (which ? OFF_SWV : OFF_SWK) + (size_t)n * WBUF * AW) + j); } }
    }
}
}

template <int NTW, bool SAMPLE> __device__ __forceinline__ void conv_unit(const float* U, const float* cache_conv, int seq, int t0, LAS float* tile, const LAS float* cw,
                                                                          const float* cb, const float* lg, const float* lb, bf16_t* ATT, int tid, int lane, int wave) {
    constexpr int NROW = 8 * NTW + 30;
    const size_t rowbase = SAMPLE ? (size_t)MP + (size_t)seq * TS : (size_t)seq * SEQ;
    for (int idx = tid; idx < NROW * 64; idx += 512) {
        const int rr = idx >> 6, c4 = idx & 63, tau = rr - 30; f32x4 v = (f32x4){0.f, 0.f, 0.f, 0.f};
        if (SAMPLE) { v = tau < 0 ? *(const f32x4*)(cache_conv + ((size_t)seq * 30 + (30 + tau)) * CWD + 4 * c4) : *(const f32x4*)(U + (rowbase + tau) * CWD + 4 * c4); }
        else if (t0 + tau >= 0) v = *(const f32x4*)(U + (rowbase + t0 + tau) * CWD + 4 * c4);
        *(LAS f32x4*)(tile + rr * CWD + 4 * c4) = v;
    }
    __syncthreads();
    f32x4 acc[NTW], uw[NTW];
    const LAS float* tw = tile + (NTW * wave) * CWD + 4 * lane;
#pragma unroll
    for (int i = 0; i < NTW; ++i) { acc[i] = (f32x4){0.f, 0.f, 0.f, 0.f}; uw[i] = *(const LAS f32x4*)(tw + i * CWD); }
#pragma unroll 1
    for (int j = 0; j < 31; ++j) {
        const f32x4 w = *(const LAS f32x4*)(cw + j * CWD + 4 * lane);
        const f32x4 nx = *(const LAS f32x4*)(tw + (NTW + j) * CWD);
#pragma unroll
        for (int i = 0; i < NTW; ++i) acc[i] += w * uw[i];
#pragma unroll
        for (int i = 0; i + 1 < NTW; ++i) uw[i] = uw[i + 1];
        uw[NTW - 1] = nx;
    }
    const f32x4 bv = *(const f32x4*)(cb + 4 * lane), gv = *(const f32x4*)(lg + 4 * lane), lv = *(const f32x4*)(lb + 4 * lane);
#pragma unroll
    for (int i = 0; i < NTW; ++i) {
        f32x4 y = acc[i] + bv;
        const float mean = wave_sum((y[0] + y[1]) + (y[2] + y[3])) * (1.0f / CWD);
        y = y - mean;
        const float var = wave_sum((y[0] * y[0] + y[1] * y[1]) + (y[2] * y[2] + y[3] * y[3])) * (1.0f / CWD);
        const float rstd = 1.0f / sqrtf(var + EPS);
        f32x4 z = y * rstd * gv + lv;
#pragma unroll
        for (int e = 0; e < 4; ++e) z[e] = z[e] * fast_rcp(1.f + fast_exp2(-z[e] * LOG2E));
        u32x2 w; w.x = pkbf(z[0], z[1]); w.y = pkbf(z[2], z[3]);
        *(u32x2*)(ATT + (rowbase + t0 + NTW * wave + i) * DM + AW + 4 * lane) = w;
    }
    __syncthreads();
}

__global__ void __launch_bounds__(512, 2) fwd_kernel(Params p) {
    extern __shared__ __attribute__((aligned(16))) unsigned char lds_raw[];
    LAS unsigned char* lds = (LAS unsigned char*)lds_raw;
    const int G = gridDim.x, bid = blockIdx.x;
    const int wave = __builtin_amdgcn_readfirstlane(threadIdx.x >> 6);
#define PHASE_IDS const int lane = fresh_lane(), tid = wave * 64 + lane; (void)tid
    unsigned char* ws = p.ws; float* out = p.out;
    bf16_t* WALL = (bf16_t*)(ws + WS_WALL); bf16_t* WOUT = (bf16_t*)(ws + WS_WOUT); bf16_t* WXQ = (bf16_t*)(ws + WS_WXQ); bf16_t* WXO = (bf16_t*)(ws + WS_WXO);
    bf16_t* WGU = (bf16_t*)(ws + WS_WGU); bf16_t* WDN = (bf16_t*)(ws + WS_WDN); bf16_t* XN = (bf16_t*)(ws + WS_XN);
    bf16_t* QB = (bf16_t*)(ws + WS_QB); bf16_t* KB = (bf16_t*)(ws + WS_KB); bf16_t* VB = (bf16_t*)(ws + WS_VB); float* U = (float*)(ws + WS_U);
    bf16_t* OP = (bf16_t*)(ws + WS_OP); float* LSE = (float*)(ws + WS_LSE); bf16_t* ATT = (bf16_t*)(ws + WS_ATT); float* X1 = (float*)(ws + WS_X1);
    float* SSQ = (float*)(ws + WS_SSQ); bf16_t* MKB = (bf16_t*)(ws + WS_MKB); bf16_t* MVT = (bf16_t*)(ws + WS_MVT); float* LSUM = (float*)(ws + WS_LSUM);
    bf16_t* XQ = (bf16_t*)(ws + WS_XQ); bf16_t* PB = (bf16_t*)(ws + WS_PB); bf16_t* XO = (bf16_t*)(ws + WS_XO); bf16_t* HB = (bf16_t*)(ws + WS_H);
    const int lo = p.ph_lo, hi = p.ph_hi;
    if (threadIdx.x < 4) ((volatile LAS unsigned*)(lds + MISC_OFF))[threadIdx.x] = 0u;
    __syncthreads();
    XcdBarrier xbar; xbar.bar = (unsigned*)(ws + WS_CTL); xbar.x = 0; xbar.st = nullptr;
    if (p.coop) xbar = xcd_barrier_post((unsigned*)(ws + WS_CTL), (volatile LAS unsigned*)(lds + MISC_OFF));
#ifndef PH_MASK
#define PH_MASK 0x7ff
#endif
#define IN(k) (((PH_MASK >> (k)) & 1) && lo <= (k) && (k) < hi)
#ifndef PROBE_DUP
#define PROBE_DUP 0
#endif
#define REP(k) for (int rep_ = 0; rep_ <= ((PROBE_DUP >> (k)) & 1); ++rep_)
#define REPSYNC if (rep_) xcd_barrier(xbar)
#define SEAM(k) do { if (IN(k) && IN((k) + 1)) { if (p.coop == 2) cg::this_grid().sync(); else xcd_barrier(xbar); } } while (0)

    if (IN(0)) REP(0) {
        REPSYNC;
        PHASE_IDS;
        LAS float* scr = (LAS float*)(lds + wave * 16384);
        const int gw = bid * 8 + wave, NGW = G * 8;
        constexpr int I_IN = 16 * 88, I_SQ = 16 * 32, I_FF = 16 * 88, I_DN = 44 * 32;
        constexpr int NITEMS = I_IN + 5 * I_SQ + 2 * I_FF + I_DN;
        for (int it = gw; it < NITEMS; it += NGW) {
            int r = it;
            if (r < I_IN) { transpose_item(p.in[10], DM, NIN, WALL, r, 1, scr, lane); continue; } r -= I_IN;
            if (r < I_SQ) { transpose_item(p.in[19], DM, DM, WALL + (size_t)2816 * DM, r, 0, scr, lane); continue; } r -= I_SQ;
            if (r < I_SQ) { transpose_item(p.in[20], DM, DM, WALL + (size_t)3840 * DM, r, 0, scr, lane); continue; } r -= I_SQ;
            if (r < I_SQ) { transpose_item(p.in[15], DM, DM, WOUT, r, 0, scr, lane); continue; } r -= I_SQ;
            if (r < I_SQ) { transpose_item(p.in[18], DM, DM, WXQ, r, 0, scr, lane); continue; } r -= I_SQ;
            if (r < I_SQ) { transpose_item(p.in[21], DM, DM, WXO, r, 0, scr, lane); continue; } r -= I_SQ;
            if (r < I_FF) { transpose_item(p.in[23], DM, DFF, WGU, r, 2, scr, lane); continue; } r -= I_FF;
            if (r < I_FF) { transpose_item(p.in[24], DM, DFF, WGU, r, 3, scr, lane); continue; } r -= I_FF;
            transpose_item(p.in[25], DFF, DM, WDN, r, 0, scr, lane);
        }
        for (int m0 = gw * 4; m0 < MALL; m0 += NGW * 4) {
            const float* base; const float* g;
            if (m0 < MP) { base = p.in[0] + (size_t)m0 * DM; g = p.in[9]; }
            else if (m0 < MTOK) { base = p.in[1] + (size_t)(m0 - MP) * DM; g = p.in[9]; }
            else { base = p.in[2] + (size_t)(m0 - MTOK) * DM; g = p.in[17]; }
            const float* const xr[4] = {base, base + DM, base + 2 * DM, base + 3 * DM};
            bf16_t* ob = XN + (size_t)m0 * DM; bf16_t* const orr[4] = {ob, ob + DM, ob + 2 * DM, ob + 3 * DM};
            rms_rows_bf16<4>(xr, g, orr, lane);
        }
        if (bid == 0) {
            float* tabg = (float*)(ws + WS_TABG);
            for (int i = tid; i < 36 * 192; i += 512) {
                const int gh = i / 192, e = i - gh * 192, g = gh / 12, h = gh - g * 12, dist = e - 31; float v = -1e30f;
                if (dist >= 0 && dist <= 128) { const int n = dist << (2 * g); int bk;
                    if (n < 16) bk = n; else { const float vv = logf((float)n / 16.0f) / 4.852030263919617f * 16.0f; bk = 16 + (int)vv; bk = bk > 31 ? 31 : bk; }
                    v = p.in[8][bk * NH + h] * LOG2E; }
                tabg[i] = v;
            }
        }
        {
            constexpr int CPER = (30 - TS) * CWD / 4;
            for (int i = bid * 512 + tid; i < NSEQ * CPER; i += G * 512) { const int n = i / CPER, j = i - n * CPER;
                ((f32x4*)(out + OFF_SCONV + (size_t)n * 30 * CWD))[j] = ((const f32x4*)(p.in[5] + (size_t)n * 30 * CWD + TS * CWD))[j]; }
        }
    }
    SEAM(0);
    if (IN(1)) REP(1) {
        REPSYNC;
#ifndef P1_NO_MAIN
        { pg8::SchedGrid S{129, 11, G, bid, (const char*)XN, (const char*)WALL, (size_t)256 * DM * 2, (size_t)256 * DM * 2};
          pg8::EpiIn E{ws, out};
          pg8::gemm_phase<pg8::EpiIn, pg8::SchedGrid, true>(lds, pg8::Cfg{DM, DM, DM}, S, E, wave); }
#endif
#ifndef P1_NO_MEM
        { const int cfirst = (129 * 11) % G;
          pg8::SchedMem S{(bid - cfirst + G) % G, (const char*)XN, (const char*)WALL};
          pg8::EpiMem E{ws, out};
          pg8::gemm_phase<pg8::EpiMem, pg8::SchedMem, true>(lds, pg8::Cfg{DM, DM, DM}, S, E, wave); }
        if (bid >= 187 && rep_ == 0) { PHASE_IDS; att::copy_range(p.in[3], p.in[4], out, 0u, 2000000u, bid - 187, G - 187, tid); }
#endif
    }
    SEAM(1);
    if (IN(2)) REP(2) {
        REPSYNC;
        PHASE_IDS;
        LAS float* tab = (LAS float*)(lds + ATT_TAB_OFF); LAS float* cw = (LAS float*)(lds + ATT_CW_OFF);
#ifndef MK_TILE_ATT
#define MK_TILE_ATT 1
#endif
        const float* tabg = (const float*)(ws + WS_TABG);
#if !MK_TILE_ATT
        for (int i = tid; i < 36 * 192; i += 512) tab[i] = tabg[i];
        __syncthreads();
#endif
        att::Ctx c{QB, KB, VB, p.in[3], p.in[4], OP, LSE, ATT};
        LAS unsigned char* vbuf = lds + ATT_V_OFF + wave * ATT_WBUF;
#ifndef PROBE_P2
#define PROBE_P2 0
#endif
#if MK_TILE_ATT
        {
            const int nl2 = __builtin_amdgcn_readfirstlane((int)((volatile LAS unsigned*)(lds + MISC_OFF))[0]), nx2 = __builtin_amdgcn_readfirstlane((int)((volatile LAS unsigned*)(lds + MISC_OFF))[1]);
            const int xi2 = __builtin_amdgcn_readfirstlane((int)((volatile LAS unsigned*)(lds + MISC_OFF))[2]), rk2 = __builtin_amdgcn_readfirstlane((int)((volatile LAS unsigned*)(lds + MISC_OFF))[3]);
            const int npair = (48 - xi2 + nx2 - 1) / nx2, nun = npair * 96;
            auto mk = [&](int Lx) -> att::TDesc { att::TDesc d; const int pair = Lx / 96, u = Lx - pair * 96, pp = xi2 + nx2 * pair; d.b = pp / 12; d.h = pp - d.b * 12; d.g = u >> 5; const int cj = u & 31;
                if (d.g == 0) { d.dil = 1; d.r = 0; d.j0 = 256 * cj; } else if (d.g == 1) { d.dil = 4; d.r = cj >> 3; d.j0 = 256 * (cj & 7); } else { d.dil = 16; d.r = cj >> 1; d.j0 = 256 * (cj & 1); }
                return d; };
            int Lx = rk2;
            att::TDesc cur = mk(Lx < nun ? Lx : 0), prv = cur;
            att::TOut po; po.o[0] = (f32x16){}; po.o[1] = (f32x16){}; po.l = 1.f; po.mx = 0.f;
            const bool any = Lx < nun;
            __builtin_amdgcn_s_waitcnt(0x0070);
            if (any) { att::t_issue_tab(tabg, cur, lds, wave, lane);
                att::t_issue_k(c, cur, lds, wave, lane); att::t_issue_q(c, cur, lds, wave, lane); att::t_issue_v(c, cur, lds, wave, lane); }
            while (Lx < nun) {
                const int Lx2 = Lx + nl2; const bool has_next = Lx2 < nun;
                const att::TDesc nxt = mk(has_next ? Lx2 : Lx);
                att::t_unit(c, prv, cur, nxt, has_next, tabg, lds, wave, po);
                prv = cur; cur = nxt; Lx = Lx2;
            }
            if (any) att::t_flush(c, prv, po, lds, wave);
            xl_barrier(xbar);
            for (int k = 0; k < npair; ++k) { const int pp = xi2 + nx2 * k, b = pp / 12, h = pp - b * 12;
                for (int ck = rk2; ck < 32; ck += nl2) att::merge_pieces<4>(c, (size_t)b * SEQ + ck * 256 + (tid >> 3), 64, h, tid & 7); }
            __syncthreads();
            for (int i = tid; i < 36 * 192; i += 512) tab[i] = tabg[i];
            __syncthreads();
        }
#endif
#if !defined(P2_NO_PROMPT) && !MK_TILE_ATT
        for (int rp_ = 0; rp_ <= (PROBE_P2 & 1) + ((PROBE_P2 >> 3) & 1); ++rp_) {
            auto mkdesc = [&](int un, int it) -> att::PDesc {
                att::PDesc d; d.b = un / 192; const int rem = un - d.b * 192; d.h = rem >> 4; const int ch = rem & 15; d.g = it >> 4; const int j = it & 15;
                if (d.g == 0) { d.dil = 1; d.r = 0; d.i0 = ch * 512 + 32 * j; } else if (d.g == 1) { d.dil = 4; d.r = j >> 2; d.i0 = ch * 128 + 32 * (j & 3); } else { d.dil = 16; d.r = j; d.i0 = ch * 32; }
                return d; };
            bf16x8 qv[4], kr[5][4];
            const int vkey_ = lane >> 3, vch_ = lane & 7;
            const int vcu = (G % 8 == 0) ? (bid & 7) * (G >> 3) + (bid >> 3) : bid;
            int un = vcu, it = wave;
            att::PDesc cur = mkdesc(un < 768 ? un : 0, it);
            if (un < 768) { att::p_load_q(c, cur, qv, vkey_, vch_);
#pragma unroll
                for (int s5 = 0; s5 < 2; ++s5) att::p_load_kv(c.KB, cur, s5, kr[s5], vkey_, vch_); }
            while (un < 768) {
                int un2 = un, it2 = it + 8; if (it2 >= 48) { it2 = wave; un2 = un + G; }
                const bool has_next = un2 < 768;
                const att::PDesc nxt = mkdesc(has_next ? un2 : un, has_next ? it2 : it);
                att::pblock(c, cur, nxt, has_next, qv, kr, tab, vbuf);
                if (un2 != un) {
                    __syncthreads();
                    const int b = un / 192, rem = un - b * 192, h = rem >> 4, ch = rem & 15;
#pragma unroll 1
                    for (int ps = 0; ps < 8; ps += 4) att::merge_pieces<4>(c, (size_t)b * SEQ + ch * 512 + ps * 64 + (tid >> 3), 64, h, tid & 7);
                }
                cur = nxt; un = un2; it = it2;
            }
        }
#endif
        {
            unsigned* cq = (unsigned*)(ws + WS_CTL) + 13200;
            volatile LAS unsigned* qw = (volatile LAS unsigned*)(lds + MISC_OFF) + 8;
            constexpr unsigned NSU = NSEQ * NH, NCP = (unsigned)(MP / 64), NIT = NSU + NCP + NSEQ;
            LAS float* cw8 = (LAS float*)(lds + 98304);
            unsigned tk_ = 0;
            if (threadIdx.x == 0) { tk_ = xb_add(cq, 1u); qw[0] = tk_; }
            __syncthreads();
            unsigned q = (unsigned)__builtin_amdgcn_readfirstlane((int)qw[0]);
            bool conv_ready = false;
            while (q < NIT) {
                __syncthreads();
                if (threadIdx.x == 0) tk_ = xb_add(cq, 1u);
                if (q < NSU) {
                    const int n = (int)q / NH, h = (int)q - n * NH;
                    if (wave == 0) att::wave_block<1>(c, n, h, 0, 1, 0, 2048, 8, tab + (0 * 12 + h) * 192, vbuf);
                    else for (int it = wave; it < 13; it += 7) {
                        LAS float* sb = (LAS float*)vbuf;
                        if (it < 5) att::sample_vblock<2>(c, n, h, 1, 4, it - 1, 512, tab + (1 * 12 + h) * 192, sb);
                        else att::sample_vblock<1>(c, n, h, 2, 16, it - 5, 128, tab + (2 * 12 + h) * 192, sb);
                    }
                    __syncthreads();
                    if (tid < 64) att::merge_pieces<1>(c, (size_t)MP + n * TS + (tid >> 3), 0, h, tid & 7);
                } else {
                    if (!conv_ready) { __syncthreads(); for (int i = tid; i < 31 * CWD; i += 512) cw8[i] = p.in[11][i]; conv_ready = true; }
                    const int un = (int)(q - NSU);
                    if (un < (int)NCP) conv_unit<8, false>(U, p.in[5], un >> 7, (un & 127) * 64, (LAS float*)(lds + ATT_V_OFF), cw8, p.in[12], p.in[13], p.in[14], ATT, tid, lane, wave);
                    else conv_unit<1, true>(U, p.in[5], un - (int)NCP, 0, (LAS float*)(lds + ATT_V_OFF), cw8, p.in[12], p.in[13], p.in[14], ATT, tid, lane, wave);
                }
                if (threadIdx.x == 0) qw[0] = tk_;
                __syncthreads();
                q = (unsigned)__builtin_amdgcn_readfirstlane((int)qw[0]);
            }
        }
    }
    SEAM(2);
    const int nl = __builtin_amdgcn_readfirstlane((int)((volatile LAS unsigned*)(lds + MISC_OFF))[0]), nx = __builtin_amdgcn_readfirstlane((int)((volatile LAS unsigned*)(lds + MISC_OFF))[1]);
    const int xi = __builtin_amdgcn_readfirstlane((int)((volatile LAS unsigned*)(lds + MISC_OFF))[2]), rk = __builtin_amdgcn_readfirstlane((int)((volatile LAS unsigned*)(lds + MISC_OFF))[3]);
    unsigned* xq_flag = (unsigned*)(ws + WS_CTL) + 3520; unsigned* xo_flag = (unsigned*)(ws + WS_CTL) + 13000;
    bool own128 = false;
    { for (int j = 0; j < 16; ++j) { const int Lx = j * nl + rk, pm = xi + nx * (Lx >> 2); if (pm >= 129) break; own128 |= (pm == 128); } }
    if (IN(3)) {
        pg8::SchedXL S{nl, rk, xi, nx, (const char*)ATT, (const char*)WOUT, (size_t)256 * DM * 2, (size_t)256 * DM * 2, 0};
        pg8::EpiRes<true> E{p.in[0], p.in[1], nullptr, XN, p.in[16], SSQ};
        pg8::gemm_phase<pg8::EpiRes<true>, pg8::SchedXL, true>(lds, pg8::Cfg{DM, DM, DM}, S, E, wave);
    }
    xl_barrier(xbar);
    if (IN(4)) {
        {   pg8::SchedXL S{nl, rk, xi, nx, (const char*)XN, (const char*)WXQ, (size_t)256 * DM * 2, (size_t)256 * DM * 2, 0};
            pg8::EpiScale E{XQ, SSQ, XQSCALE};
            pg8::gemm_phase<pg8::EpiScale, pg8::SchedXL, true>(lds, pg8::Cfg{DM, DM, DM}, S, E, wave); }
        if (own128 && threadIdx.x == 0) { __builtin_amdgcn_fence(__ATOMIC_RELEASE, "agent"); asm volatile("s_waitcnt vmcnt(0)" ::: "memory"); (void)xb_add(xq_flag, 1u); }
        {   pg8::SchedXLs S{nl, rk, xi, nx, (const char*)XQ, (const char*)MKB, 0};
            pg8::EpiSoftmax E{PB, LSUM, (LAS float*)(lds + XCH_OFF)};
            pg8::gemm_phase<pg8::EpiSoftmax, pg8::SchedXLs, true>(lds, pg8::Cfg{256, DM, DM}, S, E, wave); }
        {   pg8::SchedXLs S{nl, rk, xi, nx, (const char*)PB, (const char*)MVT, 1};
            pg8::EpiPV E{XO, LSUM};
            pg8::gemm_phase<pg8::EpiPV, pg8::SchedXLs, true>(lds, pg8::Cfg{256, DM, DM}, S, E, wave); }
        PHASE_IDS;
        if (threadIdx.x == 0) { unsigned sp = 0; while (xb_ld(xq_flag) < 4u) { __builtin_amdgcn_s_sleep(2); if (++sp > (1u << 22)) break; }
            __builtin_amdgcn_fence(__ATOMIC_ACQUIRE, "agent"); asm volatile("s_waitcnt vmcnt(0)" ::: "memory"); }
        LAS float* qs = (LAS float*)lds;
        LAS float* sc = (LAS float*)(lds + 4096);
        LAS float* red = (LAS float*)(lds + 8192);
        const int xown_ = 128 % nx; const bool dense_ = (nx * nl == G && G == NSEQ * 4 * 2 && nl >= 8);
        int un0_ = -1, un1_ = -1;
        if (dense_) { if (!(xi == xown_ && rk < 4)) un0_ = xi * nl + rk; if (xi == xown_ && rk >= 4 && rk < 8) un1_ = xown_ * nl + (rk - 4); }
        for (int it_ = 0; ; ++it_) {
            int un;
            if (dense_) { if (it_ > 1) break; un = it_ == 0 ? un0_ : un1_; if (un < 0) continue; }
            else { un = bid + it_ * G; if (un >= NSEQ * 4 * 2) break; }
            const int n = un >> 3, h = (un >> 1) & 3, half = un & 1;
            __syncthreads();
            for (int i = tid; i < 4 * 256; i += 512) { const int t = i >> 8, d = i & 255; qs[i] = __uint_as_float((unsigned)XQ[((size_t)MP + n * TS + 4 * half + t) * DM + h * 256 + d] << 16); }
            __syncthreads();
            const float* Kc = p.in[6] + ((size_t)n * NMEM * 4 + h) * 256; const float* Vc = p.in[7] + ((size_t)n * NMEM * 4 + h) * 256;
            f32x4 qv[4];
#pragma unroll
            for (int t = 0; t < 4; ++t) qv[t] = *(const LAS f32x4*)(qs + t * 256 + 4 * lane);
#pragma unroll 1
            for (int mb = 0; mb < 2; ++mb) {
                f32x4 kv[16];
#pragma unroll
                for (int k = 0; k < 16; ++k) kv[k] = *(const f32x4*)(Kc + (size_t)(wave * 32 + mb * 16 + k) * 1024 + 4 * lane);
#pragma unroll
                for (int k = 0; k < 16; ++k) {
                    float pt[4];
#pragma unroll
                    for (int t = 0; t < 4; ++t) pt[t] = wave_sum((kv[k][0] * qv[t][0] + kv[k][1] * qv[t][1]) + (kv[k][2] * qv[t][2] + kv[k][3] * qv[t][3]));
                    if (lane == 0) *(LAS f32x4*)(sc + (wave * 32 + mb * 16 + k) * 4) = (f32x4){pt[0], pt[1], pt[2], pt[3]};
                }
            }
            __syncthreads();
            if (wave < 4) {
                const int t = wave; float v[4]; float mx = -3.0e38f;
#pragma unroll
                for (int j = 0; j < 4; ++j) { v[j] = sc[(lane + 64 * j) * 4 + t]; mx = fmaxf(mx, v[j]); }
#pragma unroll
                for (int o = 1; o < 64; o <<= 1) mx = fmaxf(mx, __shfl_xor(mx, o));
                float sm = 0.f;
#pragma unroll
                for (int j = 0; j < 4; ++j) { v[j] = fast_exp2(v[j] - mx); sm += v[j]; }
                sm = wave_sum(sm); const float inv = 1.0f / sm;
#pragma unroll
                for (int j = 0; j < 4; ++j) sc[(lane + 64 * j) * 4 + t] = v[j] * inv;
            }
            __syncthreads();
            {
                const int d = tid & 255, mh = tid >> 8; f32x4 o = (f32x4){0.f, 0.f, 0.f, 0.f};
                const float* vp = Vc + (size_t)(mh * 128) * 1024 + d; const LAS float* pp = sc + (mh * 128) * 4;
#pragma unroll 1
                for (int m0 = 0; m0 < 128; m0 += 32) {
                    float vv[32];
#pragma unroll
                    for (int m = 0; m < 32; ++m) vv[m] = vp[(size_t)(m0 + m) * 1024];
#pragma unroll
                    for (int m = 0; m < 32; ++m) { const f32x4 pw = *(const LAS f32x4*)(pp + (m0 + m) * 4); o += pw * vv[m]; }
                }
                if (mh == 1) *(LAS f32x4*)(red + d * 4) = o;
                __syncthreads();
                if (mh == 0) { o += *(const LAS f32x4*)(red + d * 4);
#pragma unroll
                    for (int e = 0; e < 4; ++e) { const unsigned mine = pkbf(o[e], 0.f) & 0xffffu, nb = (unsigned)__shfl_down((int)mine, 1);
                        if (!(d & 1)) __hip_atomic_store((unsigned*)(XO + ((size_t)MP + n * TS + 4 * half + e) * DM + h * 256 + d), mine | (nb << 16), __ATOMIC_RELAXED, __HIP_MEMORY_SCOPE_AGENT); } }
            }
            asm volatile("s_waitcnt vmcnt(0)" ::: "memory"); __syncthreads();
            if (threadIdx.x == 0) (void)xb_add(xo_flag, 1u);
        }
        __syncthreads();
    }
    xl_barrier(xbar);
    if (IN(7)) {
        if (own128) {
            if (threadIdx.x == 0) { unsigned sp = 0; while (xb_ld(xo_flag) < (unsigned)(NSEQ * 8)) { __builtin_amdgcn_s_sleep(2); if (++sp > (1u << 22)) break; }
                __builtin_amdgcn_fence(__ATOMIC_ACQUIRE, "agent"); asm volatile("s_waitcnt vmcnt(0)" ::: "memory"); }
            __syncthreads();
        }
        pg8::SchedXL S{nl, rk, xi, nx, (const char*)XO, (const char*)WXO, (size_t)256 * DM * 2, (size_t)256 * DM * 2, 0};
        pg8::EpiRes<false> E{nullptr, nullptr, p.in[16], XN, p.in[22], SSQ + SSQ_STRIDE};
        pg8::gemm_phase<pg8::EpiRes<false>, pg8::SchedXL, true>(lds, pg8::Cfg{DM, DM, DM}, S, E, wave);
    }
    xl_barrier(xbar);
    const int xi0 = 128 % nx;
    const int xi9 = (nx > 1 && nl >= 4) ? (xi0 + 1) % nx : xi0;
    unsigned* h_flag = (unsigned*)(ws + WS_CTL) + 13064;
    if (IN(8)) {
        pg8::SchedXL22 S{nl, rk, xi, nx, (const char*)XN, (const char*)WGU, (size_t)256 * DM * 2, (size_t)256 * DM * 2};
        pg8::EpiSwiGLU E{HB, SSQ + SSQ_STRIDE};
        pg8::gemm_phase<pg8::EpiSwiGLU, pg8::SchedXL22, true>(lds, pg8::Cfg{DM, DM, DM}, S, E, wave);
        bool had = false;
        for (int j = 0; j < 16; ++j) { const int Lx = j * nl + rk, pm = xi + nx * (Lx / 22); if (pm >= 129) break; had |= (pm == 128); }
        if (had && threadIdx.x == 0) { __builtin_amdgcn_fence(__ATOMIC_RELEASE, "agent"); asm volatile("s_waitcnt vmcnt(0)" ::: "memory"); (void)xb_add(h_flag, 1u); }
    }
    xl_barrier(xbar);
    if (IN(9)) {
        pg8::EpiFinal E{XN, p.in[22], out + OFF_Y, p.in[26], (float*)(ws + WS_SLOT), (unsigned*)(ws + WS_CTL) + 4096, (LAS float*)(lds + XCH_OFF), wave};
        {   pg8::SchedXL S{nl, rk, xi, nx, (const char*)HB, (const char*)WDN, (size_t)256 * DFF * 2, (size_t)256 * DFF * 2, 1};
            pg8::gemm_phase<pg8::EpiFinal, pg8::SchedXL, true>(lds, pg8::Cfg{DFF, DFF, DFF}, S, E, wave); }
        if (xi == xi9 && rk < 4) {
            if (threadIdx.x == 0) { unsigned sp = 0; while (xb_ld(h_flag) < 22u) { __builtin_amdgcn_s_sleep(2); if (++sp > (1u << 22)) break; }
                __builtin_amdgcn_fence(__ATOMIC_ACQUIRE, "agent"); asm volatile("s_waitcnt vmcnt(0)" ::: "memory"); }
            __syncthreads();
            pg8::SchedOne S{128, rk, (const char*)HB, (const char*)WDN, (size_t)256 * DFF * 2, (size_t)256 * DFF * 2};
            pg8::gemm_phase<pg8::EpiFinal, pg8::SchedOne, true>(lds, pg8::Cfg{DFF, DFF, DFF}, S, E, wave);
        }
    }
    {   const bool all = (nx <= 1);
        int before = 0; for (int x = 0; x < xi; ++x) if (x != xi0) before += (x == xi9 && xi9 != xi0) ? nl - 4 : nl;
        const int mine = (xi == xi9 && xi9 != xi0) ? rk - 4 : rk;
        const int nwk = all ? nl : (nx - 1) * nl - (xi9 != xi0 ? 4 : 0), widx = all ? rk : before + mine;
        if (all || (xi != xi0 && mine >= 0)) { PHASE_IDS; att::copy_range(p.in[3], p.in[4], out, 2000000u, 23067520u, widx, nwk, tid); } }
#undef IN
#undef SEAM
}

extern "C" void kernel_launch(void* const* d_in, const int* in_sizes, int n_in, void* d_out, int out_size, void* d_ws, size_t ws_size, hipStream_t stream) {
    static int grid = 0;
    if (grid == 0) {
        if (n_in != 27 || (size_t)out_size != OUT_TOTAL || ws_size < WS_END) { fprintf(stderr, "kernel_launch: unexpected shapes: n_in %d out %d ws %zu\n", n_in, out_size, ws_size); grid = -1; return; }
        int dev = 0, cus = 0, per_cu = 0;
        (void)hipGetDevice(&dev); (void)hipDeviceGetAttribute(&cus, hipDeviceAttributeMultiprocessorCount, dev);
        if (hipFuncSetAttribute((const void*)fwd_kernel, hipFuncAttributeMaxDynamicSharedMemorySize, LDS_BYTES) != hipSuccess) { fprintf(stderr, "kernel_launch: hipFuncSetAttribute failed\n"); grid = -1; return; }
        if (hipOccupancyMaxActiveBlocksPerMultiprocessor(&per_cu, (const void*)fwd_kernel, 512, LDS_BYTES) != hipSuccess || per_cu < 1) { fprintf(stderr, "kernel_launch: occupancy query failed (%d)\n", per_cu); (void)hipGetLastError(); per_cu = 1; }
        grid = cus * 1;
        if (per_cu < 1) grid = -1;
    }
    if (grid < 0) return;
    Params p{};
    for (int i = 0; i < 27; ++i) p.in[i] = (const float*)d_in[i];
    p.out = (float*)d_out; p.ws = (unsigned char*)d_ws;
#if MK_COOP
    if (hipMemsetAsync((char*)d_ws + WS_CTL, 0, CTL_ZERO_BYTES, stream) != hipSuccess) { fprintf(stderr, "kernel_launch: memset of the barrier words failed\n"); return; }
    p.ph_lo = 0; p.ph_hi = 11; p.coop = 1;
    void* args[] = {&p};
    hipError_t e = hipLaunchCooperativeKernel((const void*)fwd_kernel, dim3(grid), dim3(512), args, LDS_BYTES, stream);
    if (e != hipSuccess) fprintf(stderr, "cooperative launch failed: %s (grid %d)\n", hipGetErrorString(e), grid);
#else
    for (int ph = 0; ph < 11; ++ph) {
        p.ph_lo = ph; p.ph_hi = ph + 1; p.coop = 0;
        hipLaunchKernelGGL(fwd_kernel, dim3(grid), dim3(512), LDS_BYTES, stream, p);
    }
#endif
}
```

Measured before the change: 1.506 ms.

## Fold KV-cache buffer copy into GEMM epilogues and rebalance tail phases

Moves the large copy of the sample window K/V cache into the updated output buffers out of a standalone tail copy loop. Most of it now runs inside the epilogues of the residual, cross-attention query, output-projection and SwiGLU GEMMs, using nontemporal loads and stores on tiles owned by particular workgroup groups. The leftover copy is redistributed over the remaining workgroups. It also moves the last SwiGLU tile onto a dedicated group behind a flag wait, and restructures the sample cross-attention PV so all K rows load at once and V is prefetched before the barrier. The aim is to hide copy bandwidth under GEMM compute and shorten the serial tail, at the cost of higher register pressure in the epilogues and more complex index bookkeeping.

```diff
diff --git a/kernel.hip b/kernel.hip
--- a/kernel.hip
+++ b/kernel.hip
@@ -202,8 +202,8 @@
     __device__ __forceinline__ const char* bptr(const Unit& u) const { return B + (size_t)u.pn * tB; }
 };
 struct SchedXL22 {
-    int nl, rk, xi, nx; const char* A; const char* B; size_t tA, tB;
-    __device__ __forceinline__ bool next(int i, Unit& u) const { const int Lx = i * nl + rk, q = Lx / 22, pm = xi + nx * q; if (pm >= 129) return false; u.pm = pm; u.pn = Lx - q * 22; u.kind = 0; return true; }
+    int nl, rk, xi, nx; const char* A; const char* B; size_t tA, tB; int skip128;
+    __device__ __forceinline__ bool next(int i, Unit& u) const { const int Lx = i * nl + rk, q = Lx / 22, pm = xi + nx * q; if (pm >= 129 || (skip128 && pm == 128)) return false; u.pm = pm; u.pn = Lx - q * 22; u.kind = 0; return true; }
     __device__ __forceinline__ const char* aptr(const Unit& u) const { return A + (size_t)u.pm * tA; }
     __device__ __forceinline__ const char* bptr(const Unit& u) const { return B + (size_t)u.pn * tB; }
 };
@@ -380,8 +380,28 @@
                 acc[ai][bj][m][1] = (f32x4){bf_lo(w.z), bf_hi(w.z), bf_lo(w.w), bf_hi(w.w)} * rg[bj][1]; }
         }
 }
+struct HostCopy {
+    const float* ck; const float* cv; float* out; unsigned base; int ncol, xskip;
+    static constexpr unsigned PER_ = (unsigned)(2048 - 8) * 768 / 4;
+    __device__ __forceinline__ bool on(const Unit& u) const { return ck != nullptr && !((xskip >> (u.pm & 7)) & 1); }
+    __device__ __forceinline__ unsigned first(const Unit& u, int wr, int wc, int fr, int fq) const { return base + (unsigned)(ncol * u.pm + u.pn) * 4096u + (unsigned)((wr * 4 + wc) * 64 + fr + 16 * fq); }
+    __device__ __forceinline__ void load(const Unit& u, int wr, int wc, int fr, int fq, f32x4 (&v)[8]) const {
+        if (!on(u)) return;
+        const unsigned cb = first(u, wr, wc, fr, fq);
+#pragma unroll
+        for (int k = 0; k < 8; ++k) { const unsigned i = cb + 512u * k, sq = i / PER_, j = i - sq * PER_, which = sq >> 5, n = sq & 31;
+            v[k] = __builtin_nontemporal_load((const f32x4*)((which ? cv : ck) + (size_t)n * 2048 * 768 + (size_t)8 * 768) + j); }
+    }
+    __device__ __forceinline__ void store(const Unit& u, int wr, int wc, int fr, int fq, const f32x4 (&v)[8]) const {
+        if (!on(u)) return;
+        const unsigned cb = first(u, wr, wc, fr, fq);
+#pragma unroll
+        for (int k = 0; k < 8; ++k) { const unsigned i = cb + 512u * k, sq = i / PER_, j = i - sq * PER_, which = sq >> 5, n = sq & 31;
+            __builtin_nontemporal_store(v[k], (f32x4*)(out + (which ? (size_t)98859008 : (size_t)48527360) + (size_t)n * 2048 * 768) + j); }
+    }
+};
 template <bool RESX> struct EpiRes {
-    const float* resP; const float* resS; const float* gp; bf16_t* XN; const float* g; float* SSQ;
+    const float* resP; const float* resS; const float* gp; bf16_t* XN; const float* g; float* SSQ; HostCopy hc;
     __device__ __forceinline__ void init(f32x4 (&acc)[2][2][4][2], const Unit& u, int wr, int wc, int fr, int fq) const {
         if (RESX) {
             const int lr0 = wr * 64 + fr, c0 = u.pn * 256 + wc * 32 + 8 * fq;
@@ -398,6 +418,7 @@
     }
     __device__ __forceinline__ void operator()(EPI_ARGS) const {
         const int lr0 = wr * 64 + fr, c0 = u.pn * 256 + wc * 32 + 8 * fq;
+        f32x4 cpv[8]; hc.load(u, wr, wc, fr, fq, cpv);
         f32x4 gv[2][2];
 #pragma unroll
         for (int bj = 0; bj < 2; ++bj)
@@ -420,6 +441,7 @@
                 ss += __shfl_xor(ss, 16); ss += __shfl_xor(ss, 32);
                 if (fq == 0) SSQ[grow * 16 + u.pn * 4 + wc] = ss;
             }
+        hc.store(u, wr, wc, fr, fq, cpv);
     }
 };
 struct EpiFinal {
@@ -457,14 +479,16 @@
             for (int k = 0; k < 4; ++k) t += __hip_atomic_load(sl + k, __ATOMIC_RELAXED, __HIP_MEMORY_SCOPE_AGENT);
             xl[1024 + row] = 1.0f / sqrtf(t * (1.0f / DM) + EPS); }
         asm volatile("s_waitcnt vmcnt(0) lgkmcnt(0)" ::: "memory"); __builtin_amdgcn_s_barrier(); asm volatile("" ::: "memory");
+        f32x4 gg[2][2];
+#pragma unroll
+        for (int bj = 0; bj < 2; ++bj) { gg[bj][0] = *(const f32x4*)(g + c0 + bj * 128); gg[bj][1] = *(const f32x4*)(g + c0 + bj * 128 + 4); }
 #pragma unroll
         for (int ai = 0; ai < 2; ++ai)
 #pragma unroll
             for (int m = 0; m < 4; ++m) {
                 const int lr = lr0 + 128 * ai + 16 * m; const float rs = xl[1024 + lr]; float* yp = Y + ((size_t)u.pm * 256 + lr) * DM + c0;
 #pragma unroll
-                for (int bj = 0; bj < 2; ++bj) { const f32x4 g0 = *(const f32x4*)(g + c0 + bj * 128), g1 = *(const f32x4*)(g + c0 + bj * 128 + 4);
-                    *(f32x4*)(yp + bj * 128) = acc[ai][bj][m][0] * rs * g0; *(f32x4*)(yp + bj * 128 + 4) = acc[ai][bj][m][1] * rs * g1; }
+                for (int bj = 0; bj < 2; ++bj) { *(f32x4*)(yp + bj * 128) = acc[ai][bj][m][0] * rs * gg[bj][0]; *(f32x4*)(yp + bj * 128 + 4) = acc[ai][bj][m][1] * rs * gg[bj][1]; }
                 asm volatile("" ::: "memory");
             }
         asm volatile("s_waitcnt lgkmcnt(0)" ::: "memory"); __builtin_amdgcn_s_barrier(); asm volatile("" ::: "memory");
@@ -489,11 +513,12 @@
             rs[ai][m] = 1.0f / sqrtf(sq * (1.0f / DM) + EPS); }
 }
 struct EpiScale {
-    bf16_t* O; const float* SSQ; float sc;
+    bf16_t* O; const float* SSQ; float sc; HostCopy hc;
     EPI_ZERO_INIT
     __device__ __forceinline__ void operator()(EPI_ARGS) const {
         const int lr0 = wr * 64 + fr, c0 = u.pn * 256 + wc * 32 + 8 * fq;
         float rsv[2][4]; rows_rstd8(SSQ, (size_t)u.pm * 256 + lr0, fq, rsv);
+        f32x4 cpv[8]; hc.load(u, wr, wc, fr, fq, cpv);
 #pragma unroll
         for (int ai = 0; ai < 2; ++ai)
 #pragma unroll
@@ -506,14 +531,23 @@
                     *(u32x4*)(O + grow * DM + c0 + bj * 128) = w;
                 }
             }
+        hc.store(u, wr, wc, fr, fq, cpv);
     }
 };
 struct EpiSwiGLU {
-    bf16_t* H; const float* SSQ;
+    bf16_t* H; const float* SSQ; const float* ck; const float* cv; float* out; int xskip;
     EPI_ZERO_INIT
     __device__ __forceinline__ void operator()(EPI_ARGS) const {
         const int lr0 = wr * 64 + fr, c0 = u.pn * 128 + wc * 32 + 8 * fq;
         float rsv[2][4]; rows_rstd8(SSQ, (size_t)u.pm * 256 + lr0, fq, rsv);
+        constexpr unsigned PER_ = (unsigned)(WBUF - TS) * AW / 4;
+        const unsigned cbase = (unsigned)(u.pm * 22 + u.pn) * 6144u + (unsigned)((wr * 4 + wc) * 64 + fr + 16 * fq);
+        const bool host = !((xskip >> (u.pm & 7)) & 1);
+        f32x4 cpv[12];
+        if (host)
+#pragma unroll
+        for (int k = 0; k < 12; ++k) { const unsigned i = cbase + 512u * k, sq = i / PER_, j = i - sq * PER_, which = sq >> 5, n = sq & 31;
+            cpv[k] = __builtin_nontemporal_load((const f32x4*)((which ? cv : ck) + (size_t)n * WBUF * AW + (size_t)TS * AW) + j); }
 #pragma unroll
         for (int ai = 0; ai < 2; ++ai)
 #pragma unroll
@@ -527,6 +561,10 @@
                 u32x4 w; w.x = pkbf(hv[0], hv[1]); w.y = pkbf(hv[2], hv[3]); w.z = pkbf(hv[4], hv[5]); w.w = pkbf(hv[6], hv[7]);
                 *(u32x4*)(H + grow * DFF + c0) = w;
             }
+        if (host)
+#pragma unroll
+        for (int k = 0; k < 12; ++k) { const unsigned i = cbase + 512u * k, sq = i / PER_, j = i - sq * PER_, which = sq >> 5, n = sq & 31;
+            __builtin_nontemporal_store(cpv[k], (f32x4*)(out + (which ? OFF_SWV : OFF_SWK) + (size_t)n * WBUF * AW) + j); }
     }
 };
 struct EpiSoftmax {
@@ -569,7 +607,7 @@
     }
 };
 struct EpiPV {
-    bf16_t* O; const float* LSUM;
+    bf16_t* O; const float* LSUM; HostCopy hc;
     EPI_ZERO_INIT
     __device__ __forceinline__ void operator()(EPI_ARGS) const {
         const int lr0 = wr * 64 + fr, c0 = u.pn * 256 + wc * 32 + 8 * fq;
@@ -578,6 +616,7 @@
         for (int ai = 0; ai < 2; ++ai)
 #pragma unroll
             for (int m = 0; m < 4; ++m) pre[ai][m] = *(const f32x4*)(LSUM + ((size_t)u.pm * 256 + lr0 + 128 * ai + 16 * m) * 16 + u.pn * 4);
+        f32x4 cpv[8]; hc.load(u, wr, wc, fr, fq, cpv);
         __builtin_amdgcn_sched_barrier(0);
 #pragma unroll
         for (int ai = 0; ai < 2; ++ai)
@@ -592,6 +631,7 @@
                     *(u32x4*)(O + grow * DM + c0 + bj * 128) = w;
                 }
             }
+        hc.store(u, wr, wc, fr, fq, cpv);
     }
 };
 }
@@ -1377,7 +1417,7 @@
           pg8::SchedMem S{(bid - cfirst + G) % G, (const char*)XN, (const char*)WALL};
           pg8::EpiMem E{ws, out};
           pg8::gemm_phase<pg8::EpiMem, pg8::SchedMem, true>(lds, pg8::Cfg{DM, DM, DM}, S, E, wave); }
-        if (bid >= 187 && rep_ == 0) { PHASE_IDS; att::copy_range(p.in[3], p.in[4], out, 0u, 2000000u, bid - 187, G - 187, tid); }
+        if (bid >= 187 && rep_ == 0) { PHASE_IDS; att::copy_range(p.in[3], p.in[4], out, 23777280u, 1290240u, bid - 187, G - 187, tid); }
 #endif
     }
     SEAM(1);
@@ -1497,23 +1537,24 @@
     const int xi = __builtin_amdgcn_readfirstlane((int)((volatile LAS unsigned*)(lds + MISC_OFF))[2]), rk = __builtin_amdgcn_readfirstlane((int)((volatile LAS unsigned*)(lds + MISC_OFF))[3]);
     unsigned* xq_flag = (unsigned*)(ws + WS_CTL) + 3520; unsigned* xo_flag = (unsigned*)(ws + WS_CTL) + 13000;
     bool own128 = false;
+    const int hxs_ = (nx == 8 && nl == 32) ? ((1 << (128 % nx)) | (1 << ((128 % nx + 1) % nx))) : 0;
     { for (int j = 0; j < 16; ++j) { const int Lx = j * nl + rk, pm = xi + nx * (Lx >> 2); if (pm >= 129) break; own128 |= (pm == 128); } }
     if (IN(3)) {
         pg8::SchedXL S{nl, rk, xi, nx, (const char*)ATT, (const char*)WOUT, (size_t)256 * DM * 2, (size_t)256 * DM * 2, 0};
-        pg8::EpiRes<true> E{p.in[0], p.in[1], nullptr, XN, p.in[16], SSQ};
+        pg8::EpiRes<true> E{p.in[0], p.in[1], nullptr, XN, p.in[16], SSQ, pg8::HostCopy{p.in[3], p.in[4], out, 17436672u, 4, hxs_}};
         pg8::gemm_phase<pg8::EpiRes<true>, pg8::SchedXL, true>(lds, pg8::Cfg{DM, DM, DM}, S, E, wave);
     }
     xl_barrier(xbar);
     if (IN(4)) {
         {   pg8::SchedXL S{nl, rk, xi, nx, (const char*)XN, (const char*)WXQ, (size_t)256 * DM * 2, (size_t)256 * DM * 2, 0};
-            pg8::EpiScale E{XQ, SSQ, XQSCALE};
+            pg8::EpiScale E{XQ, SSQ, XQSCALE, pg8::HostCopy{p.in[3], p.in[4], out, 21663744u, 4, hxs_}};
             pg8::gemm_phase<pg8::EpiScale, pg8::SchedXL, true>(lds, pg8::Cfg{DM, DM, DM}, S, E, wave); }
         if (own128 && threadIdx.x == 0) { __builtin_amdgcn_fence(__ATOMIC_RELEASE, "agent"); asm volatile("s_waitcnt vmcnt(0)" ::: "memory"); (void)xb_add(xq_flag, 1u); }
         {   pg8::SchedXLs S{nl, rk, xi, nx, (const char*)XQ, (const char*)MKB, 0};
             pg8::EpiSoftmax E{PB, LSUM, (LAS float*)(lds + XCH_OFF)};
             pg8::gemm_phase<pg8::EpiSoftmax, pg8::SchedXLs, true>(lds, pg8::Cfg{256, DM, DM}, S, E, wave); }
         {   pg8::SchedXLs S{nl, rk, xi, nx, (const char*)PB, (const char*)MVT, 1};
-            pg8::EpiPV E{XO, LSUM};
+            pg8::EpiPV E{XO, LSUM, pg8::HostCopy{nullptr, nullptr, out, 0u, 4, hxs_}};
             pg8::gemm_phase<pg8::EpiPV, pg8::SchedXLs, true>(lds, pg8::Cfg{256, DM, DM}, S, E, wave); }
         PHASE_IDS;
         if (threadIdx.x == 0) { unsigned sp = 0; while (xb_ld(xq_flag) < 4u) { __builtin_amdgcn_s_sleep(2); if (++sp > (1u << 22)) break; }
@@ -1536,20 +1577,24 @@
             f32x4 qv[4];
 #pragma unroll
             for (int t = 0; t < 4; ++t) qv[t] = *(const LAS f32x4*)(qs + t * 256 + 4 * lane);
-#pragma unroll 1
-            for (int mb = 0; mb < 2; ++mb) {
-                f32x4 kv[16];
-#pragma unroll
-                for (int k = 0; k < 16; ++k) kv[k] = *(const f32x4*)(Kc + (size_t)(wave * 32 + mb * 16 + k) * 1024 + 4 * lane);
-#pragma unroll
-                for (int k = 0; k < 16; ++k) {
+            {
+                f32x4 kv[32];
+#pragma unroll
+                for (int k = 0; k < 32; ++k) kv[k] = *(const f32x4*)(Kc + (size_t)(wave * 32 + k) * 1024 + 4 * lane);
+#pragma unroll
+                for (int k = 0; k < 32; ++k) {
                     float pt[4];
 #pragma unroll
                     for (int t = 0; t < 4; ++t) pt[t] = wave_sum((kv[k][0] * qv[t][0] + kv[k][1] * qv[t][1]) + (kv[k][2] * qv[t][2] + kv[k][3] * qv[t][3]));
-                    if (lane == 0) *(LAS f32x4*)(sc + (wave * 32 + mb * 16 + k) * 4) = (f32x4){pt[0], pt[1], pt[2], pt[3]};
+                    if (lane == 0) *(LAS f32x4*)(sc + (wave * 32 + k) * 4) = (f32x4){pt[0], pt[1], pt[2], pt[3]};
                 }
             }
-            __syncthreads();
+            const int d4 = tid & 63, mg = tid >> 6;
+            f32x4 vv[32];
+            {   const float* vp = Vc + (size_t)(mg * 32) * 1024 + 4 * d4;
+#pragma unroll
+                for (int m = 0; m < 32; ++m) vv[m] = *(const f32x4*)(vp + (size_t)m * 1024); }
+            asm volatile("s_waitcnt lgkmcnt(0)\n\ts_barrier" ::: "memory");
             if (wave < 4) {
                 const int t = wave; float v[4]; float mx = -3.0e38f;
 #pragma unroll
@@ -1563,24 +1608,26 @@
 #pragma unroll
                 for (int j = 0; j < 4; ++j) sc[(lane + 64 * j) * 4 + t] = v[j] * inv;
             }
-            __syncthreads();
+            asm volatile("s_waitcnt lgkmcnt(0)\n\ts_barrier" ::: "memory");
             {
-                const int d = tid & 255, mh = tid >> 8; f32x4 o = (f32x4){0.f, 0.f, 0.f, 0.f};
-                const float* vp = Vc + (size_t)(mh * 128) * 1024 + d; const LAS float* pp = sc + (mh * 128) * 4;
-#pragma unroll 1
-                for (int m0 = 0; m0 < 128; m0 += 32) {
-                    float vv[32];
-#pragma unroll
-                    for (int m = 0; m < 32; ++m) vv[m] = vp[(size_t)(m0 + m) * 1024];
-#pragma unroll
-                    for (int m = 0; m < 32; ++m) { const f32x4 pw = *(const LAS f32x4*)(pp + (m0 + m) * 4); o += pw * vv[m]; }
+                f32x4 o[4];
+#pragma unroll
+                for (int t = 0; t < 4; ++t) o[t] = (f32x4){0.f, 0.f, 0.f, 0.f};
+                const LAS float* pp = sc + (mg * 32) * 4;
+#pragma unroll
+                for (int m = 0; m < 32; ++m) { const f32x4 pw = *(const LAS f32x4*)(pp + m * 4);
+#pragma unroll
+                    for (int t = 0; t < 4; ++t) o[t] += vv[m] * pw[t]; }
+                LAS float* red2 = red;
+#pragma unroll
+                for (int t = 0; t < 4; ++t) *(LAS f32x4*)(red2 + (mg * 4 + t) * 256 + 4 * d4) = o[t];
+                __syncthreads();
+                {
+                    const int t = tid >> 7, d2 = (tid & 127) * 2; float s0 = 0.f, s1 = 0.f;
+#pragma unroll
+                    for (int g = 0; g < 8; ++g) { const f32x2 v2 = *(const LAS f32x2*)(red2 + (g * 4 + t) * 256 + d2); s0 += v2[0]; s1 += v2[1]; }
+                    __hip_atomic_store((unsigned*)(XO + ((size_t)MP + n * TS + 4 * half + t) * DM + h * 256 + d2), pkbf(s0, s1), __ATOMIC_RELAXED, __HIP_MEMORY_SCOPE_AGENT);
                 }
-                if (mh == 1) *(LAS f32x4*)(red + d * 4) = o;
-                __syncthreads();
-                if (mh == 0) { o += *(const LAS f32x4*)(red + d * 4);
-#pragma unroll
-                    for (int e = 0; e < 4; ++e) { const unsigned mine = pkbf(o[e], 0.f) & 0xffffu, nb = (unsigned)__shfl_down((int)mine, 1);
-                        if (!(d & 1)) __hip_atomic_store((unsigned*)(XO + ((size_t)MP + n * TS + 4 * half + e) * DM + h * 256 + d), mine | (nb << 16), __ATOMIC_RELAXED, __HIP_MEMORY_SCOPE_AGENT); } }
             }
             asm volatile("s_waitcnt vmcnt(0)" ::: "memory"); __syncthreads();
             if (threadIdx.x == 0) (void)xb_add(xo_flag, 1u);
@@ -1595,19 +1642,29 @@
             __syncthreads();
         }
         pg8::SchedXL S{nl, rk, xi, nx, (const char*)XO, (const char*)WXO, (size_t)256 * DM * 2, (size_t)256 * DM * 2, 0};
-        pg8::EpiRes<false> E{nullptr, nullptr, p.in[16], XN, p.in[22], SSQ + SSQ_STRIDE};
+        pg8::EpiRes<false> E{nullptr, nullptr, p.in[16], XN, p.in[22], SSQ + SSQ_STRIDE, pg8::HostCopy{p.in[3], p.in[4], out, 19550208u, 4, hxs_}};
         pg8::gemm_phase<pg8::EpiRes<false>, pg8::SchedXL, true>(lds, pg8::Cfg{DM, DM, DM}, S, E, wave);
+        if (hxs_ && own128 && threadIdx.x == 0) { __builtin_amdgcn_fence(__ATOMIC_RELEASE, "agent"); asm volatile("s_waitcnt vmcnt(0)" ::: "memory"); (void)xb_add((unsigned*)(ws + WS_CTL) + 13128, 1u); }
     }
     xl_barrier(xbar);
     const int xi0 = 128 % nx;
     const int xi9 = (nx > 1 && nl >= 4) ? (xi0 + 1) % nx : xi0;
     unsigned* h_flag = (unsigned*)(ws + WS_CTL) + 13064;
     if (IN(8)) {
-        pg8::SchedXL22 S{nl, rk, xi, nx, (const char*)XN, (const char*)WGU, (size_t)256 * DM * 2, (size_t)256 * DM * 2};
-        pg8::EpiSwiGLU E{HB, SSQ + SSQ_STRIDE};
+        const int xi8 = hxs_ ? (xi0 + 2) % nx : -1;
+        pg8::SchedXL22 S{nl, rk, xi, nx, (const char*)XN, (const char*)WGU, (size_t)256 * DM * 2, (size_t)256 * DM * 2, hxs_ ? 1 : 0};
+        pg8::EpiSwiGLU E{HB, SSQ + SSQ_STRIDE, p.in[3], p.in[4], out, hxs_};
         pg8::gemm_phase<pg8::EpiSwiGLU, pg8::SchedXL22, true>(lds, pg8::Cfg{DM, DM, DM}, S, E, wave);
         bool had = false;
-        for (int j = 0; j < 16; ++j) { const int Lx = j * nl + rk, pm = xi + nx * (Lx / 22); if (pm >= 129) break; had |= (pm == 128); }
+        if (!hxs_) { for (int j = 0; j < 16; ++j) { const int Lx = j * nl + rk, pm = xi + nx * (Lx / 22); if (pm >= 129) break; had |= (pm == 128); } }
+        else if (xi == xi8 && rk < 22) {
+            if (threadIdx.x == 0) { unsigned sp = 0; while (xb_ld((unsigned*)(ws + WS_CTL) + 13128) < 4u) { __builtin_amdgcn_s_sleep(2); if (++sp > (1u << 22)) break; }
+                __builtin_amdgcn_fence(__ATOMIC_ACQUIRE, "agent"); asm volatile("s_waitcnt vmcnt(0)" ::: "memory"); }
+            __syncthreads();
+            pg8::SchedOne S1{128, rk, (const char*)XN, (const char*)WGU, (size_t)256 * DM * 2, (size_t)256 * DM * 2};
+            pg8::gemm_phase<pg8::EpiSwiGLU, pg8::SchedOne, true>(lds, pg8::Cfg{DM, DM, DM}, S1, E, wave);
+            had = true;
+        }
         if (had && threadIdx.x == 0) { __builtin_amdgcn_fence(__ATOMIC_RELEASE, "agent"); asm volatile("s_waitcnt vmcnt(0)" ::: "memory"); (void)xb_add(h_flag, 1u); }
     }
     xl_barrier(xbar);
@@ -1623,11 +1680,22 @@
             pg8::gemm_phase<pg8::EpiFinal, pg8::SchedOne, true>(lds, pg8::Cfg{DFF, DFF, DFF}, S, E, wave);
         }
     }
-    {   const bool all = (nx <= 1);
-        int before = 0; for (int x = 0; x < xi; ++x) if (x != xi0) before += (x == xi9 && xi9 != xi0) ? nl - 4 : nl;
+    {
+        const bool all = (nx <= 1);
+        const int xi8e = hxs_ ? (xi0 + 2) % nx : -1;
+        int before = 0; for (int x = 0; x < xi; ++x) if (x != xi0 && x != xi8e) before += (x == xi9 && xi9 != xi0) ? nl - 4 : nl;
         const int mine = (xi == xi9 && xi9 != xi0) ? rk - 4 : rk;
-        const int nwk = all ? nl : (nx - 1) * nl - (xi9 != xi0 ? 4 : 0), widx = all ? rk : before + mine;
-        if (all || (xi != xi0 && mine >= 0)) { PHASE_IDS; att::copy_range(p.in[3], p.in[4], out, 2000000u, 23067520u, widx, nwk, tid); } }
+        const int nfull = all ? nl : (nx - 1 - (hxs_ ? 1 : 0)) * nl - (xi9 != xi0 ? 4 : 0);
+        const int nvw = hxs_ ? 4 * nfull + nl : nfull;
+        int v0 = -1, npass = 1;
+        if (all) v0 = rk; else if (xi == xi8e) v0 = 4 * nfull + rk; else if (xi != xi0 && mine >= 0) { if (hxs_) { v0 = 4 * (before + mine); npass = 4; } else v0 = before + mine; }
+        for (int pass = 0; pass < npass; ++pass) { const int widx = v0 + pass; if (v0 < 0) break;
+            PHASE_IDS;
+            const int nun_ = hxs_ ? 33 * 34 : 0;
+            for (int cc = widx; cc < nun_; cc += nvw) {
+                const int q = cc / 34, r = cc - q * 34, pm = q < 17 ? xi0 + 8 * q : xi9 + 8 * (q - 17);
+                if (r < 22) att::copy_range(p.in[3], p.in[4], out, (unsigned)(pm * 22 + r) * 6144u, 6144u, 0, 1, tid);
+                else att::copy_range(p.in[3], p.in[4], out, 17436672u + 2113536u * (unsigned)((r - 22) >> 2) + (unsigned)(pm * 4 + ((r - 22) & 3)) * 4096u, 4096u, 0, 1, tid); } } }
 #undef IN
 #undef SEAM
 }
```

Result: faster. 1.452 ms (-3.5%).
